# Performance work log

Hardware: AMD Instinct MI355X
Metric: run time of the kernel (lower is better)

## Reference

```python
"""Hybrid diffusion / flow-matching backbone: DEPTH interleaved layers over latent tokens with a context prefix.

Layer i uses token mixer (i mod 2): 0 = multi-scale centred pooling mixer (PoolFormer style),
1 = multi-head latent attention (DeepSeek-V3 style, low-rank q and kv, decoupled 2-D axial rotary key).
Each mixer branch carries a SiLU gate path (Mamba-block style) instead of a separate channel mixer.
Sandwich RMSNorm around every sub-layer, adaLN shift/scale/gate from SiLU(c) (latent) or SiLU(c_ctx) (context).
Context tokens share all layer weights, read only context tokens; latent tokens read context + latent.

Inputs:  x (BATCH, SEQ, D_MODEL), c (BATCH, D_MODEL), ctx (BATCH, CTX_LEN, D_MODEL), c_ctx (D_MODEL,), weights.
Output:  latent stream (BATCH, SEQ, D_MODEL).
"""
import jax, jax.numpy as jnp
from jax import lax

D_MODEL = 2048
BATCH = 8
SEQ = 2048
DEPTH = 2

GRID_W = 64
CTX_LEN = 256
N_MIXERS = 2
N_POOL_LAYERS = (DEPTH + N_MIXERS - 1) // N_MIXERS
N_MLA_LAYERS = DEPTH // N_MIXERS
POOL_WIDTH = D_MODEL
POOL_GROUPS = 4
POOL_GROUP_DIM = POOL_WIDTH // POOL_GROUPS
POOL_WINDOWS = (2, 4, 8, 16)
MLA_HEADS = 16
Q_LORA_RANK = 512
KV_LORA_RANK = 512
QK_NOPE_DIM = 128
QK_ROPE_DIM = 64
V_HEAD_DIM = 128
MLA_WIDTH = MLA_HEADS * V_HEAD_DIM
MLA_IN_WIDTH = Q_LORA_RANK + KV_LORA_RANK + QK_ROPE_DIM + MLA_WIDTH
MLA_SCALE = (QK_NOPE_DIM + QK_ROPE_DIM) ** -0.5
ROPE_BASE = 10000.0
Q_BLOCK = 128
NORM_EPS = 1e-6


def rms_norm(x, g):
    xf = x.astype(jnp.float32)
    y = xf * lax.rsqrt(jnp.mean(xf * xf, axis=-1, keepdims=True) + NORM_EPS)
    return (y * g.astype(jnp.float32)).astype(x.dtype)


def centred_multiscale_pool(u):
    """u (B, L, G, Cg): group g averages over a centred window POOL_WINDOWS[g] (valid positions only),
    via prefix sums, minus the token itself."""
    L = u.shape[1]
    uf = u.astype(jnp.float32)
    cs = jnp.concatenate([jnp.zeros_like(uf[:, :1]), jnp.cumsum(uf, axis=1)], axis=1)
    win = jnp.array(POOL_WINDOWS, dtype=jnp.int32)
    left = win // 2
    right = win - 1 - left
    t = jnp.arange(L, dtype=jnp.int32)[:, None]
    hi = jnp.minimum(t + right + 1, L)
    lo = jnp.maximum(t - left, 0)
    g = jnp.arange(POOL_GROUPS, dtype=jnp.int32)[None, :]
    s = cs[:, hi, g] - cs[:, lo, g]
    mean = s / (hi - lo).astype(jnp.float32)[None, :, :, None]
    return (mean - uf).astype(u.dtype)


def pool_branch(h, w_in, w_grp, b_grp, scale, w_out):
    """h (B, L, D) -> (B, L, D). One sequence (context or latent) pooled on its own."""
    B, L, _ = h.shape
    u, gate = jnp.split(h @ w_in, 2, axis=-1)
    p = centred_multiscale_pool(u.reshape(B, L, POOL_GROUPS, POOL_GROUP_DIM))
    p = jnp.einsum('blgc,gcd->blgd', p, w_grp) + b_grp
    y = p.reshape(B, L, POOL_WIDTH) * scale
    return (y * jax.nn.silu(gate)) @ w_out


def axial_rope_tables(L):
    """2-D axial rotary tables for a flattened grid of ROWS x GRID_W tokens: (L, 2, QK_ROPE_DIM//4)."""
    rows = L // GRID_W
    row = jnp.repeat(jnp.arange(rows, dtype=jnp.float32), GRID_W)
    col = jnp.tile(jnp.arange(GRID_W, dtype=jnp.float32), rows)
    n = QK_ROPE_DIM // 4
    freqs = ROPE_BASE ** (-jnp.arange(n, dtype=jnp.float32) / n)
    ang = jnp.stack([row[:, None] * freqs, col[:, None] * freqs], axis=1)
    return jnp.cos(ang), jnp.sin(ang)


def apply_axial_rope(x, cos, sin):
    """x (..., QK_ROPE_DIM): first half rotated by row angle, second half by column angle."""
    xs = x.reshape(x.shape[:-1] + (2, 2, QK_ROPE_DIM // 4))
    x1, x2 = xs[..., 0, :], xs[..., 1, :]
    cos = cos.astype(x.dtype)
    sin = sin.astype(x.dtype)
    out = jnp.stack([x1 * cos - x2 * sin, x1 * sin + x2 * cos], axis=-2)
    return out.reshape(x.shape)


def mla_project(h, w_in, q_norm, kv_norm, w_uq, w_ukv, rope):
    B, L, _ = h.shape
    proj = h @ w_in
    c_q, c_kv, k_r, gate = jnp.split(
        proj, [Q_LORA_RANK, Q_LORA_RANK + KV_LORA_RANK, Q_LORA_RANK + KV_LORA_RANK + QK_ROPE_DIM], axis=-1)
    q = (rms_norm(c_q, q_norm) @ w_uq).reshape(B, L, MLA_HEADS, QK_NOPE_DIM + QK_ROPE_DIM)
    q_nope, q_rope = q[..., :QK_NOPE_DIM], q[..., QK_NOPE_DIM:]
    kv = (rms_norm(c_kv, kv_norm) @ w_ukv).reshape(B, L, MLA_HEADS, QK_NOPE_DIM + V_HEAD_DIM)
    k_nope, v = kv[..., :QK_NOPE_DIM], kv[..., QK_NOPE_DIM:]
    if rope is not None:
        cos, sin = rope
        q_rope = apply_axial_rope(q_rope, cos[:, None], sin[:, None])
        k_r = apply_axial_rope(k_r, cos, sin)
    return q_nope, q_rope, k_nope, k_r, v, gate


def mla_attend(q_nope, q_rope, k_nope, k_rope, v):
    """q (B, Lq, H, .), k_nope/v (B, Lk, H, .), k_rope (B, Lk, R) -> (B, Lq, H, V)."""
    s = (jnp.einsum('bqhd,bkhd->bhqk', q_nope, k_nope)
         + jnp.einsum('bqhr,bkr->bhqk', q_rope, k_rope)).astype(jnp.float32) * MLA_SCALE
    p = jax.nn.softmax(s, axis=-1).astype(v.dtype)
    return jnp.einsum('bhqk,bkhd->bqhd', p, v)


def blocked_mla_attend(q_nope, q_rope, k_nope, k_rope, v):
    """Sweep Q_BLOCK-query blocks; every block sees all keys. Returns (B, L, H*V)."""
    B, L, H, _ = q_nope.shape
    nb = L // Q_BLOCK
    qn = q_nope.reshape(B, nb, Q_BLOCK, H, QK_NOPE_DIM).transpose(1, 0, 2, 3, 4)
    qr = q_rope.reshape(B, nb, Q_BLOCK, H, QK_ROPE_DIM).transpose(1, 0, 2, 3, 4)
    out = lax.map(lambda qb: mla_attend(qb[0], qb[1], k_nope, k_rope, v), (qn, qr))
    return out.transpose(1, 0, 2, 3, 4).reshape(B, L, H * V_HEAD_DIM)


def mla_branch(h_lat, h_ctx, w_in, q_norm, kv_norm, w_uq, w_ukv, w_out, need_ctx_out):
    L = h_lat.shape[1]
    rope = axial_rope_tables(L)
    qn_l, qr_l, kn_l, kr_l, v_l, g_l = mla_project(h_lat, w_in, q_norm, kv_norm, w_uq, w_ukv, rope)
    qn_c, qr_c, kn_c, kr_c, v_c, g_c = mla_project(h_ctx, w_in, q_norm, kv_norm, w_uq, w_ukv, None)
    kn = jnp.concatenate([kn_c, kn_l], axis=1)
    kr = jnp.concatenate([kr_c, kr_l], axis=1)
    v = jnp.concatenate([v_c, v_l], axis=1)
    o_lat = blocked_mla_attend(qn_l, qr_l, kn, kr, v)
    y_lat = (o_lat * jax.nn.silu(g_l)) @ w_out
    if not need_ctx_out:
        return y_lat, None
    B, Lc = h_ctx.shape[:2]
    o_ctx = mla_attend(qn_c, qr_c, kn_c, kr_c, v_c).reshape(B, Lc, MLA_WIDTH)
    y_ctx = (o_ctx * jax.nn.silu(g_c)) @ w_out
    return y_lat, y_ctx


def setup_inputs(seed: int = 0) -> dict:
    key = jax.random.key(seed)
    ks = jax.random.split(key, 20)
    nrm = jax.random.normal
    f32 = jnp.float32
    return {
        "x": nrm(ks[0], (BATCH, SEQ, D_MODEL), f32),
        "c": nrm(ks[1], (BATCH, D_MODEL), f32),
        "ctx": nrm(ks[2], (BATCH, CTX_LEN, D_MODEL), f32),
        "c_ctx": nrm(ks[3], (D_MODEL,), f32),
        "ada_w": nrm(ks[4], (DEPTH, D_MODEL, 3 * D_MODEL), f32) * D_MODEL ** -0.5,
        "ada_b": nrm(ks[5], (DEPTH, 3 * D_MODEL), f32) * 0.01,
        "pre_norm": 1.0 + 0.1 * nrm(ks[6], (DEPTH, D_MODEL), f32),
        "post_norm": 1.0 + 0.1 * nrm(ks[7], (DEPTH, D_MODEL), f32),
        "pool_w_in": nrm(ks[8], (N_POOL_LAYERS, D_MODEL, 2 * POOL_WIDTH), f32) * D_MODEL ** -0.5,
        "pool_w_grp": nrm(ks[9], (N_POOL_LAYERS, POOL_GROUPS, POOL_GROUP_DIM, POOL_GROUP_DIM), f32) * POOL_GROUP_DIM ** -0.5,
        "pool_b_grp": nrm(ks[10], (N_POOL_LAYERS, POOL_GROUPS, POOL_GROUP_DIM), f32) * 0.01,
        "pool_scale": 1.0 + 0.1 * nrm(ks[11], (N_POOL_LAYERS, POOL_WIDTH), f32),
        "pool_w_out": nrm(ks[12], (N_POOL_LAYERS, POOL_WIDTH, D_MODEL), f32) * POOL_WIDTH ** -0.5,
        "mla_w_in": nrm(ks[13], (N_MLA_LAYERS, D_MODEL, MLA_IN_WIDTH), f32) * D_MODEL ** -0.5,
        "mla_q_norm": 1.0 + 0.1 * nrm(ks[14], (N_MLA_LAYERS, Q_LORA_RANK), f32),
        "mla_kv_norm": 1.0 + 0.1 * nrm(ks[15], (N_MLA_LAYERS, KV_LORA_RANK), f32),
        "mla_w_uq": nrm(ks[16], (N_MLA_LAYERS, Q_LORA_RANK, MLA_HEADS * (QK_NOPE_DIM + QK_ROPE_DIM)), f32) * Q_LORA_RANK ** -0.5,
        "mla_w_ukv": nrm(ks[17], (N_MLA_LAYERS, KV_LORA_RANK, MLA_HEADS * (QK_NOPE_DIM + V_HEAD_DIM)), f32) * KV_LORA_RANK ** -0.5,
        "mla_w_out": nrm(ks[18], (N_MLA_LAYERS, MLA_WIDTH, D_MODEL), f32) * MLA_WIDTH ** -0.5,
    }


def reference(x, c, ctx, c_ctx, ada_w, ada_b, pre_norm, post_norm,
              pool_w_in, pool_w_grp, pool_b_grp, pool_scale, pool_w_out,
              mla_w_in, mla_q_norm, mla_kv_norm, mla_w_uq, mla_w_ukv, mla_w_out):
    for i in range(DEPTH):
        last = i == DEPTH - 1
        j = i // N_MIXERS
        is_pool = (i % N_MIXERS) == 0
        need_ctx_out = not last
        need_ctx_in = need_ctx_out or not is_pool
        shift, scale, gate = jnp.split(jax.nn.silu(c) @ ada_w[i] + ada_b[i], 3, axis=-1)
        h_lat = rms_norm(x, pre_norm[i]) * (1 + scale[:, None]) + shift[:, None]
        h_ctx = None
        gate_c = None
        if need_ctx_in:
            shift_c, scale_c, gate_c = jnp.split(jax.nn.silu(c_ctx) @ ada_w[i] + ada_b[i], 3, axis=-1)
            h_ctx = rms_norm(ctx, pre_norm[i]) * (1 + scale_c) + shift_c
        if is_pool:
            y_lat = pool_branch(h_lat, pool_w_in[j], pool_w_grp[j], pool_b_grp[j], pool_scale[j], pool_w_out[j])
            y_ctx = (pool_branch(h_ctx, pool_w_in[j], pool_w_grp[j], pool_b_grp[j], pool_scale[j], pool_w_out[j])
                     if need_ctx_out else None)
        else:
            y_lat, y_ctx = mla_branch(h_lat, h_ctx, mla_w_in[j], mla_q_norm[j], mla_kv_norm[j],
                                      mla_w_uq[j], mla_w_ukv[j], mla_w_out[j], need_ctx_out)
        x = x + gate[:, None] * rms_norm(y_lat, post_norm[i])
        if need_ctx_out:
            ctx = ctx + gate_c * rms_norm(y_ctx, post_norm[i])
    return x
```

## Files before the change

### kernel.hip

```cpp
#include <hip/hip_runtime.h>
#include <hip/hip_cooperative_groups.h>
#include <hip/hip_bf16.h>
#include <cstdio>
#include <cstdint>
namespace cg = cooperative_groups;

#ifndef MK_N_LAUNCHES
#define MK_N_LAUNCHES 1
#endif

#define LAS __attribute__((address_space(3)))
typedef unsigned short bf16_t;
typedef short bf16x8 __attribute__((ext_vector_type(8)));
typedef short s16x4 __attribute__((ext_vector_type(4)));
typedef float f32x4 __attribute__((ext_vector_type(4)));
typedef float f32x2 __attribute__((ext_vector_type(2)));
typedef float f32x16 __attribute__((ext_vector_type(16)));
typedef unsigned u32x4 __attribute__((ext_vector_type(4)));
typedef unsigned u32x2 __attribute__((ext_vector_type(2)));

constexpr int DM = 2048, NB = 8, SEQ = 2048, CTXL = 256;
constexpr int ML = NB * SEQ, MC = NB * CTXL, MT = ML + MC;
constexpr int NMLA = 3328;
constexpr float EPS = 1e-6f;
constexpr float QSCALE = 0.07216878364870322f * 1.4426950408889634f;

constexpr size_t MiB = 1u << 20;
constexpr size_t WS_MOD = 0;
constexpr size_t WS_SSQ = 512 * 1024;
constexpr size_t WS_BAR = 768 * 1024;
constexpr size_t CTL_ZERO_BYTES = 1 * MiB;
constexpr size_t WS_TAB = 1 * MiB;
constexpr size_t WS_WIN = 2 * MiB, WS_WG = 18 * MiB, WS_WOUT = 20 * MiB, WS_WMLA = 28 * MiB, WS_WUQ = 41 * MiB, WS_WUKV = 44 * MiB, WS_WMO = 48 * MiB;
constexpr size_t WS_H = 64 * MiB, WS_SG = 136 * MiB, WS_Z = 208 * MiB, WS_Y = 280 * MiB, WS_U = 352 * MiB, WS_P = 424 * MiB;
constexpr size_t WS_Q = 352 * MiB, WS_CQ = 448 * MiB, WS_CKV = 466 * MiB, WS_KR = 484 * MiB, WS_KN = WS_H, WS_V = WS_Y;
constexpr size_t WS_END = 496 * MiB;

__device__ __forceinline__ unsigned cvt_pk_bf16(float lo, float hi) { unsigned r; asm volatile("v_cvt_pk_bf16_f32 %0, %1, %2" : "=v"(r) : "v"(lo), "v"(hi)); return r; }
__device__ __forceinline__ float bf_lo(unsigned w) { return __uint_as_float(w << 16); }
__device__ __forceinline__ float bf_hi(unsigned w) { return __uint_as_float(w & 0xffff0000u); }
__device__ __forceinline__ float silu_f(float v) { return v * __builtin_amdgcn_rcpf(1.f + __builtin_amdgcn_exp2f(-1.4426950408889634f * v)); }
__device__ __forceinline__ float wave_sum(float v) {
#pragma unroll
    for (int o = 1; o < 64; o <<= 1) v += __shfl_xor(v, o);
    return v;
}

namespace pg8 {
constexpr int BM = 256, BK = 64, HALF = 128, HTB = HALF * BK * 2, STAGE_BYTES = 8 * HTB, NXCD = 8, WGM = 8;
__host__ __device__ __forceinline__ int lds_byte(int r, int c) { const int st = (r >> 4) * 2 + (c >> 5), rr = r & 15, cc = c & 31, ob = rr * 64 + cc * 2; return st * 1024 + (ob ^ (((ob >> 9) & 1) << 5)); }
__host__ __device__ __forceinline__ void stage_rc(int b, int& R, int& C) { const int st = b / 1024, sb = b % 1024, swz = sb ^ (((sb >> 9) & 1) << 5); R = (st >> 1) * 16 + swz / 64; C = (st & 1) * 32 + (swz % 64) / 2; }
__host__ __device__ __forceinline__ int perm32(int rho) { const int n = rho >> 4, i = rho & 15; return 8 * (i >> 2) + 4 * n + (i & 3); }

struct Unit { int pm, pn; };
struct Gemm { const bf16_t* A; const bf16_t* Bt; int M, N, K, lda, ldb, agrp; };

struct StaticOrder {
    int nM, nN, nwg, G, c;
    __host__ __device__ void init(int M, int N, int G_, int c_) { nM = M / BM; nN = N / BM; nwg = nM * nN; G = G_; c = c_; }
    __host__ __device__ bool next(int i, Unit& u) const {
        const long L = (long)i * G + c; if (L >= nwg) return false;
        int wgid = (int)L; { const int q = nwg / NXCD, r = nwg % NXCD, xcd = wgid % NXCD, off = wgid / NXCD; wgid = (xcd < r ? xcd * (q + 1) : r * (q + 1) + (xcd - r) * q) + off; }
        const int nig = WGM * nN, gid = wgid / nig, fm = gid * WGM, gsz = (nM - fm) < WGM ? (nM - fm) : WGM;
        u.pm = fm + ((wgid % nig) % gsz); u.pn = (wgid % nig) / gsz; return true;
    }
};

template <class Epi>
__device__ __forceinline__ void gemm_phase(LAS unsigned char* lds, const Gemm g, const StaticOrder& S, const Epi& E) {
    const int tid = threadIdx.x, wid = __builtin_amdgcn_readfirstlane(tid >> 6), lane = tid & 63, wr = wid >> 2, wc = wid & 3, fr = lane & 15, fq = lane >> 4;
    const int K = g.K, nt = K / BK;
    unsigned voffA[2], voffB[2];
#pragma unroll
    for (int i = 0; i < 2; ++i) { int R, C; stage_rc(tid * 16 + i * 8192, R, C); const int Rb = Epi::PERM ? ((R & ~31) + perm32(R & 31)) : R;
        voffA[i] = (unsigned)(R * g.lda + C) * 2u; voffB[i] = (unsigned)(Rb * g.ldb + C) * 2u; }
    const size_t kstep = (size_t)(BK * 2);
    const size_t hsA = (size_t)HALF * g.lda * 2, hsB = (size_t)HALF * g.ldb * 2;
    const size_t tsA = 2 * hsA, tsB = 2 * hsB;
    const unsigned ldsw = (unsigned)wid * 1024u;
    const int aoff = lds_byte(wr * 64 + fr, fq * 8), boff = lds_byte(wc * 32 + fr, fq * 8);
#define PG8_SA(b, h) (((b) * 2 + (h)) * HTB)
#define PG8_SB(b, h) ((4 + (b) * 2 + (h)) * HTB)
#define PG8_STAGE(bufoff, gbase, voff) do { _Pragma("unroll") for (int _i = 0; _i < 2; ++_i) \
        __builtin_amdgcn_global_load_lds((const unsigned*)((const char*)(gbase) + (voff)[_i]), (LAS unsigned*)(lds + (bufoff) + ldsw + _i * 8192), 16, 0, 0); } while (0)
#define PG8_LDA(dst, b, h) do { _Pragma("unroll") for (int m = 0; m < 4; ++m) _Pragma("unroll") for (int k = 0; k < 2; ++k) dst[m][k] = *(const LAS bf16x8*)(lds + PG8_SA(b, h) + aoff + m * 2048 + k * 1024); } while (0)
#define PG8_LDB(dst, b, h) do { _Pragma("unroll") for (int n = 0; n < 2; ++n) _Pragma("unroll") for (int k = 0; k < 2; ++k) dst[n][k] = *(const LAS bf16x8*)(lds + PG8_SB(b, h) + boff + n * 2048 + k * 1024); } while (0)
#define PG8_MMA(ai, bj, At, Bt) do { __builtin_amdgcn_s_setprio(1); _Pragma("unroll") for (int m = 0; m < 4; ++m) _Pragma("unroll") for (int n = 0; n < 2; ++n) _Pragma("unroll") for (int k = 0; k < 2; ++k) \
        acc[ai][bj][m][n] = __builtin_amdgcn_mfma_f32_16x16x32_bf16(Bt[n][k], At[m][k], acc[ai][bj][m][n], 0, 0, 0); __builtin_amdgcn_s_setprio(0); } while (0)
#define PG8_WAIT_V(n) asm volatile("s_waitcnt vmcnt(" #n ")" ::: "memory")
#define PG8_WAIT_L(n) asm volatile("s_waitcnt lgkmcnt(" #n ")" ::: "memory")
#define PG8_BAR __builtin_amdgcn_s_barrier()
#define PG8_SCHED __builtin_amdgcn_sched_barrier(0)
#define PG8_AOFF(u) ((g.agrp > 0) ? (size_t)((u).pn / g.agrp) * (size_t)K * 2 : (size_t)0)
    Unit cur, nxt; int ui = 0;
    if (!S.next(0, cur)) return;
    f32x4 acc[2][2][4][2];
#pragma unroll
    for (int a = 0; a < 2; ++a)
#pragma unroll
        for (int b = 0; b < 2; ++b)
#pragma unroll
            for (int m = 0; m < 4; ++m)
#pragma unroll
                for (int n = 0; n < 2; ++n) acc[a][b][m][n] = (f32x4){0.f, 0.f, 0.f, 0.f};
    bf16x8 At[4][2], B0[2][2], B1[2][2];
    const char* cA = (const char*)g.A + (size_t)cur.pm * tsA + PG8_AOFF(cur); const char* cB = (const char*)g.Bt + (size_t)cur.pn * tsB;
    PG8_STAGE(PG8_SB(0, 0), cB, voffB); PG8_STAGE(PG8_SB(0, 1), cB + hsB, voffB); PG8_STAGE(PG8_SA(0, 0), cA, voffA); PG8_STAGE(PG8_SA(0, 1), cA + hsA, voffA);
    if (wr == 1) PG8_BAR;
    PG8_WAIT_V(2); PG8_BAR;
    PG8_STAGE(PG8_SB(1, 0), cB + kstep, voffB); PG8_STAGE(PG8_SA(1, 0), cA + kstep, voffA); PG8_STAGE(PG8_SB(1, 1), cB + hsB + kstep, voffB);
    PG8_WAIT_V(6); PG8_BAR;
    for (;;) {
        const bool has_next = S.next(ui + 1, nxt);
        const char* nA = has_next ? (const char*)g.A + (size_t)nxt.pm * tsA + PG8_AOFF(nxt) : cA; const char* nB = has_next ? (const char*)g.Bt + (size_t)nxt.pn * tsB : cB;
        for (int t = 0; t < nt; t += 2) {
            const bool last = (t == nt - 2);
            const char* a1 = cA + (size_t)(t + 1) * kstep;
            const char* a2 = last ? nA : cA + (size_t)(t + 2) * kstep; const char* b2 = last ? nB : cB + (size_t)(t + 2) * kstep;
            const char* a3 = a2 + kstep; const char* b3 = b2 + kstep;
            PG8_LDB(B0, 0, 0); PG8_LDB(B1, 0, 1); PG8_SCHED; PG8_LDA(At, 0, 0); PG8_STAGE(PG8_SA(1, 1), a1 + hsA, voffA);
            PG8_WAIT_V(8); PG8_WAIT_L(0); PG8_BAR; PG8_MMA(0, 0, At, B0); PG8_MMA(0, 1, At, B1); PG8_BAR; PG8_SCHED;
            PG8_LDA(At, 0, 1); PG8_STAGE(PG8_SB(0, 0), b2, voffB); PG8_STAGE(PG8_SB(0, 1), b2 + hsB, voffB); PG8_STAGE(PG8_SA(0, 0), a2, voffA);
            PG8_WAIT_V(8); PG8_WAIT_L(0); PG8_BAR; PG8_MMA(1, 0, At, B0); PG8_MMA(1, 1, At, B1); PG8_BAR; PG8_SCHED;
            PG8_LDB(B0, 1, 0); PG8_LDB(B1, 1, 1); PG8_SCHED; PG8_LDA(At, 1, 0); PG8_STAGE(PG8_SA(0, 1), a2 + hsA, voffA);
            PG8_WAIT_V(8); PG8_WAIT_L(0); PG8_BAR; PG8_MMA(0, 0, At, B0); PG8_MMA(0, 1, At, B1); PG8_BAR; PG8_SCHED;
            PG8_LDA(At, 1, 1); PG8_STAGE(PG8_SB(1, 0), b3, voffB); PG8_STAGE(PG8_SB(1, 1), b3 + hsB, voffB); PG8_STAGE(PG8_SA(1, 0), a3, voffA);
            PG8_WAIT_V(8); PG8_WAIT_L(0); PG8_BAR; PG8_MMA(1, 0, At, B0); PG8_MMA(1, 1, At, B1); PG8_BAR; PG8_SCHED;
        }
        if (wr == 0) PG8_BAR;
        E(acc, cur, wr, wc, fr, fq);
        if (!has_next) break;
#pragma unroll
        for (int a = 0; a < 2; ++a)
#pragma unroll
            for (int b = 0; b < 2; ++b)
#pragma unroll
                for (int m = 0; m < 4; ++m)
#pragma unroll
                    for (int n = 0; n < 2; ++n) acc[a][b][m][n] = (f32x4){0.f, 0.f, 0.f, 0.f};
        cur = nxt; cA = nA; cB = nB; ++ui;
        if (wr == 1) PG8_BAR;
    }
    PG8_WAIT_V(0);
    PG8_BAR;
#undef PG8_SA
#undef PG8_SB
#undef PG8_STAGE
#undef PG8_LDA
#undef PG8_LDB
#undef PG8_MMA
#undef PG8_WAIT_V
#undef PG8_WAIT_L
#undef PG8_BAR
#undef PG8_SCHED
#undef PG8_AOFF
}

__device__ __forceinline__ u32x4 pack8(f32x4 v0, f32x4 v1) { u32x4 w; w.x = cvt_pk_bf16(v0[0], v0[1]); w.y = cvt_pk_bf16(v0[2], v0[3]); w.z = cvt_pk_bf16(v1[0], v1[1]); w.w = cvt_pk_bf16(v1[2], v1[3]); return w; }
__device__ __forceinline__ f32x4 silu4(f32x4 v) { return (f32x4){silu_f(v[0]), silu_f(v[1]), silu_f(v[2]), silu_f(v[3])}; }

struct EpiPlain {
    static constexpr bool PERM = true;
    bf16_t* O; int ldc;
    __device__ __forceinline__ void operator()(const f32x4 (&acc)[2][2][4][2], const Unit& u, int wr, int wc, int fr, int fq) const {
        const int row0 = u.pm * BM + wr * 64 + fr, col0 = u.pn * BM + wc * 32 + 8 * fq;
#pragma unroll
        for (int ai = 0; ai < 2; ++ai)
#pragma unroll
            for (int m = 0; m < 4; ++m) { bf16_t* rowp = O + (size_t)(row0 + ai * HALF + m * 16) * ldc + col0;
#pragma unroll
                for (int bj = 0; bj < 2; ++bj) *(u32x4*)(rowp + bj * HALF) = pack8(acc[ai][bj][m][0], acc[ai][bj][m][1]); }
    }
};
struct EpiPoolIn {
    static constexpr bool PERM = true;
    bf16_t* U; bf16_t* SG;
    __device__ __forceinline__ void operator()(const f32x4 (&acc)[2][2][4][2], const Unit& u, int wr, int wc, int fr, int fq) const {
        const int t = u.pn >> 3; bf16_t* base = t ? SG : U;
        const int row0 = u.pm * BM + wr * 64 + fr, col0 = (u.pn & 7) * BM + wc * 32 + 8 * fq;
#pragma unroll
        for (int ai = 0; ai < 2; ++ai)
#pragma unroll
            for (int m = 0; m < 4; ++m) { bf16_t* rowp = base + (size_t)(row0 + ai * HALF + m * 16) * DM + col0;
#pragma unroll
                for (int bj = 0; bj < 2; ++bj) { f32x4 v0 = acc[ai][bj][m][0], v1 = acc[ai][bj][m][1];
                    if (t) { v0 = silu4(v0); v1 = silu4(v1); }
                    *(u32x4*)(rowp + bj * HALF) = pack8(v0, v1); } }
    }
};
struct EpiGrp {
    static constexpr bool PERM = true;
    const bf16_t* SG; bf16_t* Z; const float* bias; const float* scale;
    __device__ __forceinline__ void operator()(const f32x4 (&acc)[2][2][4][2], const Unit& u, int wr, int wc, int fr, int fq) const {
        const int row0 = u.pm * BM + wr * 64 + fr, col0 = u.pn * BM + wc * 32 + 8 * fq;
        f32x4 bv[2][2], sv[2][2];
#pragma unroll
        for (int bj = 0; bj < 2; ++bj)
#pragma unroll
            for (int n = 0; n < 2; ++n) { bv[bj][n] = *(const f32x4*)(bias + col0 + bj * HALF + 4 * n); sv[bj][n] = *(const f32x4*)(scale + col0 + bj * HALF + 4 * n); }
#pragma unroll
        for (int ai = 0; ai < 2; ++ai)
#pragma unroll
            for (int m = 0; m < 4; ++m) { const size_t off = (size_t)(row0 + ai * HALF + m * 16) * DM + col0;
#pragma unroll
                for (int bj = 0; bj < 2; ++bj) { const u32x4 gw = *(const u32x4*)(SG + off + bj * HALF);
                    f32x4 v0 = (acc[ai][bj][m][0] + bv[bj][0]) * sv[bj][0], v1 = (acc[ai][bj][m][1] + bv[bj][1]) * sv[bj][1];
                    v0 = v0 * (f32x4){bf_lo(gw.x), bf_hi(gw.x), bf_lo(gw.y), bf_hi(gw.y)}; v1 = v1 * (f32x4){bf_lo(gw.z), bf_hi(gw.z), bf_lo(gw.w), bf_hi(gw.w)};
                    *(u32x4*)(Z + off + bj * HALF) = pack8(v0, v1); } }
    }
};
struct EpiMlaIn {
    static constexpr bool PERM = true;
    bf16_t *CQ, *CKV, *KR, *SG; float* ssq; const f32x2* tab;
    __device__ __forceinline__ void operator()(const f32x4 (&acc)[2][2][4][2], const Unit& u, int wr, int wc, int fr, int fq) const {
        const int pn = u.pn, row0 = u.pm * BM + wr * 64 + fr;
        if (pn < 4) {
            bf16_t* base = pn < 2 ? CQ : CKV; float* ss = ssq + (pn < 2 ? 0 : MT);
            const int col0 = (pn & 1) * BM + wc * 32 + 8 * fq;
#pragma unroll
            for (int ai = 0; ai < 2; ++ai)
#pragma unroll
                for (int m = 0; m < 4; ++m) { const int row = row0 + ai * HALF + m * 16; bf16_t* rowp = base + (size_t)row * 512 + col0; float s = 0.f;
#pragma unroll
                    for (int bj = 0; bj < 2; ++bj) { const f32x4 v0 = acc[ai][bj][m][0], v1 = acc[ai][bj][m][1];
                        s += (v0[0] * v0[0] + v0[1] * v0[1]) + (v0[2] * v0[2] + v0[3] * v0[3]) + (v1[0] * v1[0] + v1[1] * v1[1]) + (v1[2] * v1[2] + v1[3] * v1[3]);
                        *(u32x4*)(rowp + bj * HALF) = pack8(v0, v1); }
                    s += __shfl_xor(s, 16); s += __shfl_xor(s, 32);
                    if (fq == 0) atomicAdd(ss + row, s); }
        } else if (pn < 12) {
            if (u.pm < ML / BM) {
                const int col0 = (pn - 4) * BM + wc * 32 + 8 * fq;
#pragma unroll
                for (int ai = 0; ai < 2; ++ai)
#pragma unroll
                    for (int m = 0; m < 4; ++m) { bf16_t* rowp = SG + (size_t)(row0 + ai * HALF + m * 16) * DM + col0;
#pragma unroll
                        for (int bj = 0; bj < 2; ++bj) *(u32x4*)(rowp + bj * HALF) = pack8(silu4(acc[ai][bj][m][0]), silu4(acc[ai][bj][m][1])); }
            }
        } else {
            if (wc < 2) {
                const bool lat = u.pm < ML / BM;
#pragma unroll
                for (int ai = 0; ai < 2; ++ai)
#pragma unroll
                    for (int m = 0; m < 4; ++m) { const int row = row0 + ai * HALF + m * 16;
                        f32x4 v0 = acc[ai][0][m][0], v1 = acc[ai][0][m][1];
                        if (lat) {
                            const int t = row & (SEQ - 1), pos = wc == 0 ? (t >> 6) : (t & 63);
                            const f32x2* tp = tab + pos * 16 + 8 * (fq & 1);
                            f32x4 p0, p1;
#pragma unroll
                            for (int j = 0; j < 4; ++j) { p0[j] = __shfl_xor(v0[j], 32); p1[j] = __shfl_xor(v1[j], 32); }
                            const bool first = fq < 2;
#pragma unroll
                            for (int j = 0; j < 4; ++j) { const f32x2 c0 = tp[j], c1 = tp[4 + j];
                                v0[j] = first ? (v0[j] * c0.x - p0[j] * c0.y) : (p0[j] * c0.y + v0[j] * c0.x);
                                v1[j] = first ? (v1[j] * c1.x - p1[j] * c1.y) : (p1[j] * c1.y + v1[j] * c1.x); }
                        }
                        *(u32x4*)(KR + (size_t)row * 64 + wc * 32 + 8 * fq) = pack8(v0, v1); }
            }
        }
    }
};
struct EpiQ {
    static constexpr bool PERM = false;
    bf16_t* Q; const float* ssq; const f32x2* tab;
    __device__ __forceinline__ void operator()(const f32x4 (&acc)[2][2][4][2], const Unit& u, int wr, int wc, int fr, int fq) const {
        const int row0 = u.pm * BM + wr * 64 + fr;
#pragma unroll
        for (int ai = 0; ai < 2; ++ai)
#pragma unroll
            for (int m = 0; m < 4; ++m) { const int row = row0 + ai * HALF + m * 16; const float rs = __builtin_amdgcn_rsqf(ssq[row] * (1.f / 512.f) + EPS) * QSCALE; const int t = row & (SEQ - 1);
#pragma unroll
                for (int bj = 0; bj < 2; ++bj) { const int gcol = u.pn * 8 + bj * 4 + wc, hg = gcol % 6;
                    f32x4 x1 = acc[ai][bj][m][0] * rs, x2 = acc[ai][bj][m][1] * rs;
                    if (hg >= 4) { const int pos = hg == 4 ? (t >> 6) : (t & 63); const f32x2* tp = tab + pos * 16 + 4 * fq;
#pragma unroll
                        for (int j = 0; j < 4; ++j) { const f32x2 cs = tp[j]; const float a = x1[j], b = x2[j]; x1[j] = a * cs.x - b * cs.y; x2[j] = a * cs.y + b * cs.x; } }
                    bf16_t* p = Q + (size_t)row * 3072 + gcol * 32 + 4 * fq;
                    u32x2 w0, w1; w0.x = cvt_pk_bf16(x1[0], x1[1]); w0.y = cvt_pk_bf16(x1[2], x1[3]); w1.x = cvt_pk_bf16(x2[0], x2[1]); w1.y = cvt_pk_bf16(x2[2], x2[3]);
                    *(u32x2*)p = w0; *(u32x2*)(p + 16) = w1; } }
    }
};
struct EpiKV {
    static constexpr bool PERM = true;
    bf16_t* KN; bf16_t* V; const float* ssq;
    __device__ __forceinline__ void operator()(const f32x4 (&acc)[2][2][4][2], const Unit& u, int wr, int wc, int fr, int fq) const {
        const int row0 = u.pm * BM + wr * 64 + fr, col0 = u.pn * 128 + wc * 32 + 8 * fq;
#pragma unroll
        for (int ai = 0; ai < 2; ++ai)
#pragma unroll
            for (int m = 0; m < 4; ++m) { const int row = row0 + ai * HALF + m * 16; const float rs = __builtin_amdgcn_rsqf(ssq[row] * (1.f / 512.f) + EPS);
                *(u32x4*)(KN + (size_t)row * DM + col0) = pack8(acc[ai][0][m][0] * rs, acc[ai][0][m][1] * rs);
                *(u32x4*)(V + (size_t)row * DM + col0) = pack8(acc[ai][1][m][0] * rs, acc[ai][1][m][1] * rs); }
    }
};
}

namespace att {
constexpr int NW = 8, QBLK = 32, KVBLK = 64, NT = (CTXL + SEQ) / KVBLK;
constexpr int SHM_V = KVBLK * 128 * 2, SHM_K = KVBLK * 192 * 2;
constexpr int NQREG = 6, SHM_QR = (12 - NQREG) * 8192, SHM_ATTN = 2 * SHM_V + 2 * SHM_K + NW * 64 * 4 + SHM_QR;
constexpr float THRL = 8.f * 1.4426950408889634f;
#define KSWZ(row, colB) ((row) * 384 + ((colB) ^ (((row) & 7) << 4)))
#define SBAR() __builtin_amdgcn_sched_barrier(0)
__device__ __forceinline__ int crow(int r, int hi) { return (r & 3) + 8 * (r >> 2) + 4 * hi; }
__device__ __forceinline__ void partialSM(f32x16& p0, f32x16& p1, float& m_reg, float& mn, float& alpha) {
  float pmax = p0[0];
#pragma unroll
  for (int r = 1; r < 16; ++r) pmax = fmaxf(pmax, p0[r]);
#pragma unroll
  for (int r = 0; r < 16; ++r) pmax = fmaxf(pmax, p1[r]);
  { auto rr = __builtin_amdgcn_permlane32_swap(__float_as_uint(pmax), __float_as_uint(pmax), false, false);
    pmax = fmaxf(__uint_as_float(rr[0]), __uint_as_float(rr[1])); }
  if (__builtin_expect(__all(pmax - m_reg <= THRL), 1)) { mn = m_reg; alpha = 1.f; }
  else { mn = fmaxf(m_reg, pmax); alpha = __builtin_amdgcn_exp2f(m_reg - mn); m_reg = mn; }
#pragma unroll
  for (int r = 0; r < 16; ++r) p0[r] = p0[r] - mn;
#pragma unroll
  for (int r = 0; r < 16; ++r) p1[r] = p1[r] - mn;
#pragma unroll
  for (int r = 0; r < 16; ++r) p0[r] = __builtin_amdgcn_exp2f(p0[r]);
}
__device__ __forceinline__ void finishSM(f32x16& p0, f32x16& p1, float alpha, float& l_reg, bf16x8& pa0, bf16x8& pa1, bf16x8& pa2, bf16x8& pa3) {
#pragma unroll
  for (int r = 0; r < 16; ++r) p1[r] = __builtin_amdgcn_exp2f(p1[r]);
  float ps = 0;
#pragma unroll
  for (int r = 0; r < 16; ++r) ps += p0[r];
#pragma unroll
  for (int r = 0; r < 16; ++r) ps += p1[r];
  { auto rr = __builtin_amdgcn_permlane32_swap(__float_as_uint(ps), __float_as_uint(ps), false, false);
    ps = __uint_as_float(rr[0]) + __uint_as_float(rr[1]); }
  l_reg = l_reg * alpha + ps;
#define PK4(P, BASE, OUT) do { unsigned a0 = cvt_pk_bf16(P[BASE + 0], P[BASE + 1]), a1 = cvt_pk_bf16(P[BASE + 2], P[BASE + 3]);   \
    unsigned b0 = cvt_pk_bf16(P[BASE + 4], P[BASE + 5]), b1 = cvt_pk_bf16(P[BASE + 6], P[BASE + 7]);                              \
    auto r0 = __builtin_amdgcn_permlane32_swap(a0, b0, false, false); auto r1 = __builtin_amdgcn_permlane32_swap(a1, b1, false, false); \
    u32x4 w = {r0[0], r1[0], r0[1], r1[1]}; OUT = *reinterpret_cast<bf16x8*>(&w); } while (0)
  PK4(p0, 0, pa0); PK4(p0, 8, pa1); PK4(p1, 0, pa2); PK4(p1, 8, pa3);
#undef PK4
}
__device__ __forceinline__ void qkt(f32x16& p0, f32x16& p1, const char* Ks, const bf16x8* qr, const char* Qr, int r32, int hi) {
  p0 = f32x16{}; p1 = f32x16{};
#pragma unroll
  for (int d0 = 0; d0 < 12; ++d0) { const int cb = (d0 * 16 + hi * 8) * 2;
    bf16x8 b0 = *reinterpret_cast<const bf16x8*>(Ks + KSWZ(r32, cb));
    bf16x8 b1 = *reinterpret_cast<const bf16x8*>(Ks + KSWZ(32 + r32, cb));
    const bf16x8 qf = d0 < NQREG ? qr[d0 < NQREG ? d0 : 0] : *reinterpret_cast<const bf16x8*>(Qr + (d0 - NQREG) * 8192);
    p0 = __builtin_amdgcn_mfma_f32_32x32x16_bf16(b0, qf, p0, 0, 0, 0);
    p1 = __builtin_amdgcn_mfma_f32_32x32x16_bf16(b1, qf, p1, 0, 0, 0); }
}
__device__ __forceinline__ int v_st(int k, int c) { const int kk = (k & ~0xC) | ((k & 4) << 1) | ((k & 8) >> 1); return ((kk >> 3) * 4 + (c >> 5)) * 512 + ((kk & 7) * 32 + (c & 31)) * 2; }
__device__ __forceinline__ int v_rd_base(int lane) { return ((lane & 3) << 3) | (((lane >> 2) & 3) << 6) | (((lane >> 4) & 1) << 5) | (((lane >> 5) & 1) << 8); }
constexpr int v_rd_off(int d0, int ks, int half) { return d0 * 512 + ks * 4096 + half * 2048; }
template <int OFF> __device__ __forceinline__ s16x4 tr_read(int vb) {
  s16x4 r; asm volatile("ds_read_b64_tr_b16 %0, %1 offset:%2" : "=&v"(r) : "v"(vb), "i"(OFF) : "memory"); return r;
}
template <int D0> __device__ __forceinline__ void pv_one(f32x16& od, int vb, bf16x8 pa0, bf16x8 pa1, bf16x8 pa2, bf16x8 pa3) {
  const s16x4 l0 = tr_read<v_rd_off(D0, 0, 0)>(vb), h0 = tr_read<v_rd_off(D0, 0, 1)>(vb), l1 = tr_read<v_rd_off(D0, 1, 0)>(vb), h1 = tr_read<v_rd_off(D0, 1, 1)>(vb);
  const s16x4 l2 = tr_read<v_rd_off(D0, 2, 0)>(vb), h2 = tr_read<v_rd_off(D0, 2, 1)>(vb), l3 = tr_read<v_rd_off(D0, 3, 0)>(vb), h3 = tr_read<v_rd_off(D0, 3, 1)>(vb);
  asm volatile("s_waitcnt lgkmcnt(0)" ::: "memory"); SBAR();
#define PK(L, H) (bf16x8){L[0], L[1], L[2], L[3], H[0], H[1], H[2], H[3]}
  od = __builtin_amdgcn_mfma_f32_32x32x16_bf16(pa0, PK(l0, h0), od, 0, 0, 0);
  od = __builtin_amdgcn_mfma_f32_32x32x16_bf16(pa1, PK(l1, h1), od, 0, 0, 0);
  od = __builtin_amdgcn_mfma_f32_32x32x16_bf16(pa2, PK(l2, h2), od, 0, 0, 0);
  od = __builtin_amdgcn_mfma_f32_32x32x16_bf16(pa3, PK(l3, h3), od, 0, 0, 0);
#undef PK
}
__device__ __forceinline__ void pv_d0(f32x16* o, int vb, bf16x8 pa0, bf16x8 pa1, bf16x8 pa2, bf16x8 pa3) {
  pv_one<0>(o[0], vb, pa0, pa1, pa2, pa3); pv_one<1>(o[1], vb, pa0, pa1, pa2, pa3); pv_one<2>(o[2], vb, pa0, pa1, pa2, pa3); pv_one<3>(o[3], vb, pa0, pa1, pa2, pa3);
}
__device__ __forceinline__ void attn_unit(const bf16_t* __restrict__ Q, const bf16_t* __restrict__ KN, const bf16_t* __restrict__ KR, const bf16_t* __restrict__ V,
                                          const bf16_t* __restrict__ SG, bf16_t* __restrict__ Z, int b, int h, int q0, char* lds) {
  const int tid = threadIdx.x, wid = tid >> 6, lane = tid & 63, r32 = lane & 31, hi = lane >> 5;
  char* V_lds = lds; char* K_lds = lds + 2 * SHM_V;
  float* wsf = (float*)(lds + 2 * SHM_V + 2 * SHM_K) + wid * 64; float* li_l = wsf; float* al_l = wsf + 32;
  char* Qr = lds + 2 * SHM_V + 2 * SHM_K + NW * 64 * 4 + tid * 16;
  float m_reg = -1e30f, l_reg = 0; f32x16 o[4] = {}; bf16x8 qr[NQREG];
  const bf16_t* Qw = Q + (size_t)(q0 + wid * QBLK + r32) * 3072 + h * 192 + hi * 8;
  __syncthreads();
#pragma unroll
  for (int d0 = 0; d0 < NQREG; ++d0) qr[d0] = *reinterpret_cast<const bf16x8*>(Qw + d0 * 16);
#pragma unroll
  for (int d0 = NQREG; d0 < 12; ++d0) *reinterpret_cast<bf16x8*>(Qr + (d0 - NQREG) * 8192) = *reinterpret_cast<const bf16x8*>(Qw + d0 * 16);
  const int sr = tid >> 4, sc = (tid & 15) * 8, vst0 = v_st(sr, sc), vst1 = v_st(32 + sr, sc);
  const int rr = tid >> 3, rc = (tid & 7) * 8;
  const int vb0 = (int)(uintptr_t)V_lds + v_rd_base(lane);
  const bf16_t* KNh = KN + h * 128 + sc; const bf16_t* Vh = V + h * 128 + sc; const bf16_t* KRh = KR + rc;
  bf16x8 vs0, vs1, ks0, ks1, kr0;
#define KROW(j) ((j) < 4 ? ML + b * CTXL + (j) * KVBLK : b * SEQ + ((j) - 4) * KVBLK)
#define SLOAD(j) do { const int rb_ = KROW(j); vs0 = *reinterpret_cast<const bf16x8*>(Vh + (size_t)(rb_ + sr) * DM); vs1 = *reinterpret_cast<const bf16x8*>(Vh + (size_t)(rb_ + 32 + sr) * DM); \
    ks0 = *reinterpret_cast<const bf16x8*>(KNh + (size_t)(rb_ + sr) * DM); ks1 = *reinterpret_cast<const bf16x8*>(KNh + (size_t)(rb_ + 32 + sr) * DM); \
    kr0 = *reinterpret_cast<const bf16x8*>(KRh + (size_t)(rb_ + rr) * 64); } while (0)
#define SWRITE(bb) do { *(bf16x8*)(V_lds + (bb) * SHM_V + vst0) = vs0; *(bf16x8*)(V_lds + (bb) * SHM_V + vst1) = vs1; const int kc = sc * 2;               \
    *(bf16x8*)(K_lds + (bb) * SHM_K + KSWZ(sr, kc)) = ks0; *(bf16x8*)(K_lds + (bb) * SHM_K + KSWZ(32 + sr, kc)) = ks1;                       \
    *(bf16x8*)(K_lds + (bb) * SHM_K + KSWZ(rr, 256 + rc * 2)) = kr0; } while (0)
#define SWAIT() asm volatile("s_waitcnt vmcnt(0)" ::: "memory")
#define RESC(a) do { if (__any((a) < 1.f)) { if (hi == 0) al_l[r32] = (a); asm volatile("s_waitcnt lgkmcnt(0)" ::: "memory"); \
    _Pragma("unroll") for (int d = 0; d < 4; ++d) _Pragma("unroll") for (int r = 0; r < 16; ++r) o[d][r] *= al_l[crow(r, hi)]; } } while (0)
  f32x16 pA0, pA1, pB0, pB1; float mnA, mnB, alA, alB; bf16x8 pa0, pa1, pa2, pa3;
  SLOAD(0); SWAIT(); SWRITE(0); __syncthreads();
  qkt(pA0, pA1, K_lds, qr, Qr, r32, hi); partialSM(pA0, pA1, m_reg, mnA, alA);
  SLOAD(1);
  SWAIT(); SWRITE(1); __syncthreads();
  for (int j = 1; j + 1 < NT; j += 2) {
    SBAR(); qkt(pB0, pB1, K_lds + SHM_K, qr, Qr, r32, hi);
    finishSM(pA0, pA1, alA, l_reg, pa0, pa1, pa2, pa3); SBAR();
    SLOAD(j + 1); SBAR();
    pv_d0(o, vb0, pa0, pa1, pa2, pa3); partialSM(pB0, pB1, m_reg, mnB, alB);
    __syncthreads(); SWAIT(); SWRITE(0);
    RESC(alB); __syncthreads();
    SBAR(); qkt(pA0, pA1, K_lds, qr, Qr, r32, hi);
    finishSM(pB0, pB1, alB, l_reg, pa0, pa1, pa2, pa3); SBAR();
    SLOAD(j + 2); SBAR();
    pv_d0(o, vb0 + SHM_V, pa0, pa1, pa2, pa3); partialSM(pA0, pA1, m_reg, mnA, alA);
    __syncthreads(); SWAIT(); SWRITE(1);
    RESC(alA); __syncthreads();
  }
  SBAR(); qkt(pB0, pB1, K_lds + SHM_K, qr, Qr, r32, hi);
  finishSM(pA0, pA1, alA, l_reg, pa0, pa1, pa2, pa3); SBAR();
  pv_d0(o, vb0, pa0, pa1, pa2, pa3); partialSM(pB0, pB1, m_reg, mnB, alB);
  __syncthreads(); RESC(alB);
  finishSM(pB0, pB1, alB, l_reg, pa0, pa1, pa2, pa3); SBAR();
  pv_d0(o, vb0 + SHM_V, pa0, pa1, pa2, pa3);
  if (hi == 0) li_l[r32] = l_reg; asm volatile("s_waitcnt lgkmcnt(0)" ::: "memory");
  float rli[16];
#pragma unroll
  for (int r = 0; r < 16; ++r) rli[r] = __builtin_amdgcn_rcpf(li_l[crow(r, hi)]);
  const size_t ob = (size_t)(q0 + wid * QBLK) * DM + h * 128 + r32;
#pragma unroll
  for (int r = 0; r < 16; ++r) { const size_t orow = ob + (size_t)crow(r, hi) * DM;
#pragma unroll
    for (int d0 = 0; d0 < 4; ++d0) { const float g = __uint_as_float((unsigned)SG[orow + d0 * 32] << 16); const float z = o[d0][r] * rli[r] * g;
      Z[orow + d0 * 32] = (bf16_t)(cvt_pk_bf16(z, 0.f) & 0xffffu); } }
#undef KROW
#undef SLOAD
#undef SWRITE
#undef SWAIT
#undef RESC
}
}


#define XB_TMO      128
#define XB_XCNT(j)  (256  + 64 * (j))
#define XB_XSUB(j)  (1280 + 64 * (j))
#define XB_XGEN(j)  (2304 + 64 * (j))
#define XB_TOP      3328
#define XB_TOPGEN   3392
#define XCD_BAR_WORDS 3456
#define XB_SPIN_CAP (1u << 22)
__device__ __forceinline__ unsigned xb_ld(unsigned* p)              { return __hip_atomic_load(p, __ATOMIC_RELAXED, __HIP_MEMORY_SCOPE_AGENT); }
__device__ __forceinline__ unsigned xb_add(unsigned* p, unsigned v) { return __hip_atomic_fetch_add(p, v, __ATOMIC_RELAXED, __HIP_MEMORY_SCOPE_AGENT); }
__device__ __forceinline__ unsigned xb_xcc_id() { return (unsigned)__builtin_amdgcn_s_getreg((3 << 11) | 20) & 0xFu; }
#define XB_SPIN(cond, bar) do { unsigned _sp = 0; while (cond) { __builtin_amdgcn_s_sleep(1); \
    if ((++_sp & 255u) == 0u) { if (xb_ld(&(bar)[XB_TMO])) break; if (_sp > XB_SPIN_CAP) { atomicAdd(&(bar)[XB_TMO], 1u); break; } } } } while (0)
struct XcdBarrier { unsigned* bar; unsigned x; volatile LAS unsigned* st; };
__device__ __forceinline__ XcdBarrier xcd_barrier_post(unsigned* bar, volatile LAS unsigned* st) {
    XcdBarrier b; b.bar = bar; b.x = xb_xcc_id(); b.st = st;
    if (threadIdx.x == 0) (void)xb_add(&bar[XB_XCNT(b.x)], 1u);
    return b;
}
__device__ __forceinline__ void xcd_barrier_complete(unsigned* bar, unsigned x, unsigned& nloc, unsigned& nx) {
    const unsigned G = gridDim.x;
    unsigned sum, cnt, mine, sp = 0u;
    for (;;) {
        sum = 0u; cnt = 0u; mine = 0u;
#pragma unroll
        for (unsigned j = 0; j < 16; ++j) { const unsigned c = xb_ld(&bar[XB_XCNT(j)]); sum += c; cnt += (c > 0u) ? 1u : 0u; mine = (j == x) ? c : mine; }
        if (sum == G) break;
        __builtin_amdgcn_s_sleep(1);
        if ((++sp & 255u) == 0u) { if (xb_ld(&bar[XB_TMO])) break; if (sp > XB_SPIN_CAP) { atomicAdd(&bar[XB_TMO], 1u); break; } }
    }
    nloc = mine > 0u ? mine : 1u; nx = cnt > 0u ? cnt : 1u;
}
__device__ __forceinline__ void xcd_barrier(const XcdBarrier& b) {
    asm volatile("s_waitcnt vmcnt(0)" ::: "memory");
    __syncthreads();
    if (threadIdx.x == 0) {
        unsigned* bar = b.bar;
        __builtin_amdgcn_s_waitcnt(0);
        unsigned nloc = b.st[0], nx = b.st[1];
        if (nloc == 0u) { xcd_barrier_complete(bar, b.x, nloc, nx); b.st[0] = nloc; b.st[1] = nx; }
        const unsigned old = xb_add(&bar[XB_XSUB(b.x)], 1u);
        const unsigned gen = old / nloc;
        if (old + 1u == (gen + 1u) * nloc) {
            __builtin_amdgcn_fence(__ATOMIC_RELEASE, "agent");
            asm volatile("s_waitcnt vmcnt(0)" ::: "memory");
            const unsigned og = xb_add(&bar[XB_TOP], 1u);
            const unsigned tg = og / nx;
            if (og + 1u == (tg + 1u) * nx) xb_add(&bar[XB_TOPGEN], 1u);
            else XB_SPIN(xb_ld(&bar[XB_TOPGEN]) == tg, bar);
            __builtin_amdgcn_fence(__ATOMIC_ACQUIRE, "agent");
            xb_add(&bar[XB_XGEN(b.x)], 1u);
            asm volatile("s_waitcnt vmcnt(0)" ::: "memory");
        } else {
            XB_SPIN(xb_ld(&bar[XB_XGEN(b.x)]) == gen, bar);
            __builtin_amdgcn_fence(__ATOMIC_ACQUIRE, "agent");
            asm volatile("s_waitcnt vmcnt(0)" ::: "memory");
        }
    }
    __syncthreads();
}
constexpr int NWAVES = 8;
constexpr int LDS_BYTES = 147456;
constexpr int N_PHASES = 12;
constexpr int MISC_OFF = 135168;

struct Args { const float* in[19]; float* out; unsigned char* ws; int ph_lo, ph_hi; };

struct Frame {
    LAS unsigned char* lds;
    int tid, lane, wave, gw, NGW, G;
    unsigned char* ws;
};

__device__ __forceinline__ void tr_item(const float* W, int K, int N, bf16_t* WT, const float* gk, LAS float* scr, int item, int lane, bool mla_reorder = false) {
    const int nblk = N / 32, kb = item / nblk, nb = item % nblk, k0 = 64 * kb, n0 = 32 * nb;
    const int d0 = mla_reorder ? (nb < 32 ? n0 : (nb < 34 ? n0 + 2048 : n0 - 64)) : n0;
#pragma unroll 8
    for (int i = 0; i < 32; ++i) { const int kk = 2 * i + (lane >> 5); float v = W[(size_t)(k0 + kk) * N + n0 + (lane & 31)]; if (gk) v *= gk[k0 + kk]; scr[kk * 33 + (lane & 31)] = v; }
    asm volatile("s_waitcnt lgkmcnt(0)" ::: "memory");
    const int c = lane & 7;
#pragma unroll
    for (int j = 0; j < 4; ++j) { const int n = (lane >> 3) + 8 * j; const LAS float* s = scr + (8 * c) * 33 + n;
        u32x4 o; o.x = cvt_pk_bf16(s[0 * 33], s[1 * 33]); o.y = cvt_pk_bf16(s[2 * 33], s[3 * 33]); o.z = cvt_pk_bf16(s[4 * 33], s[5 * 33]); o.w = cvt_pk_bf16(s[6 * 33], s[7 * 33]);
        *(u32x4*)(WT + (size_t)(d0 + n) * K + k0 + 8 * c) = o; }
    asm volatile("s_waitcnt lgkmcnt(0)" ::: "memory");
}

__device__ __forceinline__ void gemv_item(const float* c, const float* c_ctx, const float* ada_w, const float* ada_b, float* mod, int it, int lane) {
    const int l = it / 768, rem = it % 768, kc = rem / 24, cgp = rem % 24, k0 = kc * 64;
    float s[9];
#pragma unroll
    for (int r = 0; r < 8; ++r) s[r] = silu_f(c[r * DM + k0 + lane]);
    s[8] = silu_f(c_ctx[k0 + lane]);
    const float* W = ada_w + (size_t)l * DM * 6144 + (size_t)k0 * 6144 + cgp * 256 + lane * 4;
    f32x4 acc[9];
#pragma unroll
    for (int r = 0; r < 9; ++r) acc[r] = (f32x4){0.f, 0.f, 0.f, 0.f};
#pragma unroll 8
    for (int kk = 0; kk < 64; ++kk) { const f32x4 w = *(const f32x4*)(W + (size_t)kk * 6144);
#pragma unroll
        for (int r = 0; r < 9; ++r) { const float sk = __uint_as_float(__builtin_amdgcn_readlane(__float_as_uint(s[r]), kk)); acc[r] += w * sk; } }
    const int col = cgp * 256 + lane * 4;
    f32x4 bv = (f32x4){0.f, 0.f, 0.f, 0.f};
    if (kc == 0) bv = *(const f32x4*)(ada_b + l * 6144 + col);
#pragma unroll
    for (int r = 0; r < 9; ++r) { float* m = mod + (size_t)(l * 9 + r) * 6144 + col;
#pragma unroll
        for (int j = 0; j < 4; ++j) atomicAdd(m + j, acc[r][j] + bv[j]); }
}

__device__ __forceinline__ void load_row_f32(const float* p, int lane, f32x4 (&v)[8]) {
#pragma unroll
    for (int j = 0; j < 8; ++j) v[j] = *(const f32x4*)(p + 4 * lane + 256 * j);
}
__device__ __forceinline__ float sumsq8(const f32x4 (&v)[8]) {
    float s = 0.f;
#pragma unroll
    for (int j = 0; j < 8; ++j) s += (v[j][0] * v[j][0] + v[j][1] * v[j][1]) + (v[j][2] * v[j][2] + v[j][3] * v[j][3]);
    return wave_sum(s);
}
__device__ __forceinline__ void modulate_store(const f32x4 (&v)[8], float rstd, const float* pn, const float* modr, bf16_t* orow, int lane) {
#pragma unroll
    for (int j = 0; j < 8; ++j) { const int col = 4 * lane + 256 * j;
        const f32x4 g = *(const f32x4*)(pn + col), sh = *(const f32x4*)(modr + col), sc = *(const f32x4*)(modr + DM + col);
        const f32x4 hh = v[j] * rstd * g * (sc + 1.f) + sh;
        u32x2 w; w.x = cvt_pk_bf16(hh[0], hh[1]); w.y = cvt_pk_bf16(hh[2], hh[3]);
        *(u32x2*)(orow + col) = w; }
}

__global__ void __launch_bounds__(NWAVES * 64, 2) mk_fwd(Args args) {
    extern __shared__ __attribute__((aligned(16))) unsigned char lds[];
    cg::grid_group grid = cg::this_grid();
    Frame F;
    F.lds = (LAS unsigned char*)lds;
    F.tid = threadIdx.x; F.lane = F.tid & 63; F.wave = __builtin_amdgcn_readfirstlane(F.tid >> 6);
    F.G = gridDim.x; F.gw = blockIdx.x * NWAVES + F.wave; F.NGW = F.G * NWAVES; F.ws = args.ws;
    unsigned char* ws = args.ws;
    const int lo = args.ph_lo, hi = args.ph_hi;
#ifndef PHASE_MASK
#define PHASE_MASK 0xFFF
#endif
#define IN(k) (((PHASE_MASK >> (k)) & 1) && lo <= (k) && (k) < hi)
#define SEAM(k) do { if (IN(k) && IN((k) + 1)) { if ((k) == 0) grid.sync(); else xcd_barrier(bar); } } while (0)
    volatile LAS unsigned* MISC = (volatile LAS unsigned*)(F.lds + MISC_OFF);
    if (F.tid < 16) MISC[F.tid] = 0u;
    __syncthreads();
    XcdBarrier bar; bar.bar = (unsigned*)(args.ws + WS_BAR); bar.x = 0; bar.st = MISC;
    if (hi - lo > 1) bar = xcd_barrier_post((unsigned*)(args.ws + WS_BAR), MISC);
    const float* x = args.in[0]; const float* c = args.in[1]; const float* ctx = args.in[2]; const float* c_ctx = args.in[3];
    const float* ada_w = args.in[4]; const float* ada_b = args.in[5]; const float* pre_norm = args.in[6]; const float* post_norm = args.in[7];
    float* mod = (float*)(ws + WS_MOD); float* ssq = (float*)(ws + WS_SSQ); f32x2* tab = (f32x2*)(ws + WS_TAB);
    bf16_t* WIN = (bf16_t*)(ws + WS_WIN); bf16_t* WG = (bf16_t*)(ws + WS_WG); bf16_t* WOUT = (bf16_t*)(ws + WS_WOUT); bf16_t* WMLA = (bf16_t*)(ws + WS_WMLA);
    bf16_t* WUQ = (bf16_t*)(ws + WS_WUQ); bf16_t* WUKV = (bf16_t*)(ws + WS_WUKV); bf16_t* WMO = (bf16_t*)(ws + WS_WMO);
    bf16_t* H = (bf16_t*)(ws + WS_H); bf16_t* SG = (bf16_t*)(ws + WS_SG); bf16_t* Z = (bf16_t*)(ws + WS_Z); bf16_t* Y = (bf16_t*)(ws + WS_Y);
    bf16_t* U = (bf16_t*)(ws + WS_U); bf16_t* P = (bf16_t*)(ws + WS_P); bf16_t* Q = (bf16_t*)(ws + WS_Q); bf16_t* CQ = (bf16_t*)(ws + WS_CQ);
    bf16_t* CKV = (bf16_t*)(ws + WS_CKV); bf16_t* KR = (bf16_t*)(ws + WS_KR); bf16_t* KN = (bf16_t*)(ws + WS_KN); bf16_t* V = (bf16_t*)(ws + WS_V);
    const int NTHR = F.G * NWAVES * 64;
#define FRESH() int gtid; do { int t_ = threadIdx.x; asm volatile("" : "+v"(t_)); F.tid = t_; F.lane = t_ & 63; gtid = blockIdx.x * (NWAVES * 64) + t_; (void)gtid; } while (0)

    if (IN(0)) { FRESH();
        LAS float* scr = (LAS float*)(F.lds + F.wave * 16384);
        constexpr int I_GEMV = 2 * 32 * 24;
        constexpr int I_WIN = 32 * 128, I_WG = 4 * 8 * 16, I_WOUT = 32 * 64, I_WMLA = 32 * 98, I_WUQ = 8 * 96, I_WUKV = 8 * 128, I_WMO = 32 * 64;
        constexpr int NITEMS = I_GEMV + I_WIN + I_WG + I_WOUT + I_WMLA + I_WUQ + I_WUKV + I_WMO;
        for (int it = F.gw; it < NITEMS; it += F.NGW) {
            int r = it;
            if (r < I_GEMV) { gemv_item(c, c_ctx, ada_w, ada_b, mod, r, F.lane); continue; } r -= I_GEMV;
            if (r < I_WIN) { tr_item(args.in[8], DM, 4096, WIN, nullptr, scr, r, F.lane); continue; } r -= I_WIN;
            if (r < I_WG) { const int g = r / 128; tr_item(args.in[9] + (size_t)g * 512 * 512, 512, 512, WG + (size_t)g * 512 * 512, nullptr, scr, r % 128, F.lane); continue; } r -= I_WG;
            if (r < I_WOUT) { tr_item(args.in[12], DM, DM, WOUT, nullptr, scr, r, F.lane); continue; } r -= I_WOUT;
            if (r < I_WMLA) { tr_item(args.in[13], DM, 3136, WMLA, nullptr, scr, r, F.lane, true); continue; } r -= I_WMLA;
            if (r < I_WUQ) { tr_item(args.in[16], 512, 3072, WUQ, args.in[14], scr, r, F.lane); continue; } r -= I_WUQ;
            if (r < I_WUKV) { tr_item(args.in[17], 512, 4096, WUKV, args.in[15], scr, r, F.lane); continue; } r -= I_WUKV;
            tr_item(args.in[18], DM, DM, WMO, nullptr, scr, r, F.lane);
        }
        for (int i = gtid; i < (NMLA - 3136) * DM / 8; i += NTHR) *(u32x4*)(WMLA + (size_t)3136 * DM + (size_t)i * 8) = (u32x4){0u, 0u, 0u, 0u};
        if (gtid < 1024) { const int pos = gtid >> 4, i = gtid & 15; const float fr = powf(10000.f, -(float)i / 16.f); const float ang = (float)pos * fr; float sn, cs; sincosf(ang, &sn, &cs); tab[gtid] = (f32x2){cs, sn}; }
    }
    SEAM(0);
    if (IN(1)) { FRESH();
        for (int row = F.gw; row < MT; row += F.NGW) {
            const bool lat = row < ML; const float* src = lat ? x + (size_t)row * DM : ctx + (size_t)(row - ML) * DM; const int r = lat ? row / SEQ : 8;
            f32x4 v[8]; load_row_f32(src, F.lane, v);
            const float rstd = __builtin_amdgcn_rsqf(sumsq8(v) * (1.f / DM) + EPS);
            modulate_store(v, rstd, pre_norm, mod + (size_t)r * 6144, H + (size_t)row * DM, F.lane);
        }
    }
    SEAM(1);
    if (IN(2)) {
        pg8::Gemm g{H, WIN, MT, 4096, DM, DM, DM, 0}; pg8::StaticOrder S; S.init(MT, 4096, F.G, (int)blockIdx.x);
        pg8::EpiPoolIn E{U, SG};
        pg8::gemm_phase<pg8::EpiPoolIn>(F.lds, g, S, E);
    }
    SEAM(2);
    if (IN(3)) { FRESH();
        for (int item = gtid; item < (MT / 16) * 256; item += NTHR) {
            const int cc = item & 255, row0 = (item >> 8) * 16;
            int base, L; if (row0 < ML) { base = row0 & ~(SEQ - 1); L = SEQ; } else { base = ML + ((row0 - ML) & ~(CTXL - 1)); L = CTXL; }
            const int t0 = row0 - base, gidx = cc >> 6, win = 2 << gidx, left = win >> 1, right = win - 1 - left;
            const bf16_t* Ub = U + (size_t)base * DM + cc * 8; bf16_t* Pb = P + (size_t)base * DM + cc * 8;
            float S8[8];
#pragma unroll
            for (int e = 0; e < 8; ++e) S8[e] = 0.f;
            const int ta = t0 - left < 0 ? 0 : t0 - left, tb = t0 + right > L - 1 ? L - 1 : t0 + right;
            for (int t = ta; t <= tb; ++t) { const u32x4 w = *(const u32x4*)(Ub + (size_t)t * DM);
                S8[0] += bf_lo(w.x); S8[1] += bf_hi(w.x); S8[2] += bf_lo(w.y); S8[3] += bf_hi(w.y); S8[4] += bf_lo(w.z); S8[5] += bf_hi(w.z); S8[6] += bf_lo(w.w); S8[7] += bf_hi(w.w); }
#pragma unroll 4
            for (int i = 0; i < 16; ++i) { const int t = t0 + i; const int lo_ = t - left < 0 ? 0 : t - left, hi_ = t + right + 1 > L ? L : t + right + 1;
                const float inv = 1.f / (float)(hi_ - lo_);
                const u32x4 w = *(const u32x4*)(Ub + (size_t)t * DM);
                u32x4 o; o.x = cvt_pk_bf16(S8[0] * inv - bf_lo(w.x), S8[1] * inv - bf_hi(w.x)); o.y = cvt_pk_bf16(S8[2] * inv - bf_lo(w.y), S8[3] * inv - bf_hi(w.y));
                o.z = cvt_pk_bf16(S8[4] * inv - bf_lo(w.z), S8[5] * inv - bf_hi(w.z)); o.w = cvt_pk_bf16(S8[6] * inv - bf_lo(w.w), S8[7] * inv - bf_hi(w.w));
                *(u32x4*)(Pb + (size_t)t * DM) = o;
                const int tn = t + 1 + right, to = t - left;
                if (tn < L) { const u32x4 a = *(const u32x4*)(Ub + (size_t)tn * DM);
                    S8[0] += bf_lo(a.x); S8[1] += bf_hi(a.x); S8[2] += bf_lo(a.y); S8[3] += bf_hi(a.y); S8[4] += bf_lo(a.z); S8[5] += bf_hi(a.z); S8[6] += bf_lo(a.w); S8[7] += bf_hi(a.w); }
                if (to >= 0) { const u32x4 a = *(const u32x4*)(Ub + (size_t)to * DM);
                    S8[0] -= bf_lo(a.x); S8[1] -= bf_hi(a.x); S8[2] -= bf_lo(a.y); S8[3] -= bf_hi(a.y); S8[4] -= bf_lo(a.z); S8[5] -= bf_hi(a.z); S8[6] -= bf_lo(a.w); S8[7] -= bf_hi(a.w); }
            }
        }
    }
    SEAM(3);
    if (IN(4)) {
        pg8::Gemm g{P, WG, MT, DM, 512, DM, 512, 2}; pg8::StaticOrder S; S.init(MT, DM, F.G, (int)blockIdx.x);
        pg8::EpiGrp E{SG, Z, args.in[10], args.in[11]};
        pg8::gemm_phase<pg8::EpiGrp>(F.lds, g, S, E);
    }
    SEAM(4);
    if (IN(5)) {
        pg8::Gemm g{Z, WOUT, MT, DM, DM, DM, DM, 0}; pg8::StaticOrder S; S.init(MT, DM, F.G, (int)blockIdx.x);
        pg8::EpiPlain E{Y, DM};
        pg8::gemm_phase<pg8::EpiPlain>(F.lds, g, S, E);
    }
    SEAM(5);
    if (IN(6)) { FRESH();
        for (int row = F.gw; row < MT; row += F.NGW) {
            const bool lat = row < ML; const float* src = lat ? x + (size_t)row * DM : ctx + (size_t)(row - ML) * DM; const int r = lat ? row / SEQ : 8;
            f32x4 v[8], y[8]; load_row_f32(src, F.lane, v);
            const bf16_t* yr = Y + (size_t)row * DM;
#pragma unroll
            for (int j = 0; j < 8; ++j) { const u32x2 w = *(const u32x2*)(yr + 4 * F.lane + 256 * j); y[j] = (f32x4){bf_lo(w.x), bf_hi(w.x), bf_lo(w.y), bf_hi(w.y)}; }
            const float rsy = __builtin_amdgcn_rsqf(sumsq8(y) * (1.f / DM) + EPS);
            const float* m0 = mod + (size_t)r * 6144;
#pragma unroll
            for (int j = 0; j < 8; ++j) { const int col = 4 * F.lane + 256 * j; const f32x4 gt = *(const f32x4*)(m0 + 2 * DM + col), pn = *(const f32x4*)(post_norm + col);
                v[j] = v[j] + gt * (y[j] * rsy * pn);
                if (lat) *(f32x4*)(args.out + (size_t)row * DM + col) = v[j]; }
            const float rstd = __builtin_amdgcn_rsqf(sumsq8(v) * (1.f / DM) + EPS);
            modulate_store(v, rstd, pre_norm + DM, mod + (size_t)(9 + r) * 6144, H + (size_t)row * DM, F.lane);
        }
    }
    SEAM(6);
    if (IN(7)) {
        pg8::Gemm g{H, WMLA, MT, NMLA, DM, DM, DM, 0}; pg8::StaticOrder S; S.init(MT, NMLA, F.G, (int)blockIdx.x);
        pg8::EpiMlaIn E{CQ, CKV, KR, SG, ssq, tab};
        pg8::gemm_phase<pg8::EpiMlaIn>(F.lds, g, S, E);
    }
    SEAM(7);
    if (IN(8)) {
        { pg8::Gemm g{CQ, WUQ, ML, 3072, 512, 512, 512, 0}; pg8::StaticOrder S; S.init(ML, 3072, F.G, (int)blockIdx.x);
          pg8::EpiQ E{Q, ssq, tab};
          pg8::gemm_phase<pg8::EpiQ>(F.lds, g, S, E); }
        { pg8::Gemm g{CKV, WUKV, MT, 4096, 512, 512, 512, 0}; pg8::StaticOrder S; S.init(MT, 4096, F.G, (int)blockIdx.x);
          pg8::EpiKV E{KN, V, ssq + MT};
          pg8::gemm_phase<pg8::EpiKV>(F.lds, g, S, E); }
    }
    SEAM(8);
    if (IN(9)) {
        const int bx = blockIdx.x, vcu = (F.G % 8 == 0) ? (bx % 8) * (F.G / 8) + bx / 8 : bx;
        for (int un = vcu; un < NB * 16 * (SEQ / 256); un += F.G) {
            const int qb = un & 7, h = (un >> 3) & 15, b = un >> 7;
            att::attn_unit(Q, KN, KR, V, SG, Z, b, h, b * SEQ + qb * 256, (char*)lds);
        }
    }
    SEAM(9);
    if (IN(10)) {
        pg8::Gemm g{Z, WMO, ML, DM, DM, DM, DM, 0}; pg8::StaticOrder S; S.init(ML, DM, F.G, (int)blockIdx.x);
        pg8::EpiPlain E{Y, DM};
        pg8::gemm_phase<pg8::EpiPlain>(F.lds, g, S, E);
    }
    SEAM(10);
    if (IN(11)) { FRESH();
        for (int row = F.gw; row < ML; row += F.NGW) {
            const int r = row / SEQ;
            f32x4 v[8], y[8]; load_row_f32(args.out + (size_t)row * DM, F.lane, v);
            const bf16_t* yr = Y + (size_t)row * DM;
#pragma unroll
            for (int j = 0; j < 8; ++j) { const u32x2 w = *(const u32x2*)(yr + 4 * F.lane + 256 * j); y[j] = (f32x4){bf_lo(w.x), bf_hi(w.x), bf_lo(w.y), bf_hi(w.y)}; }
            const float rsy = __builtin_amdgcn_rsqf(sumsq8(y) * (1.f / DM) + EPS);
            const float* m1 = mod + (size_t)(9 + r) * 6144;
#pragma unroll
            for (int j = 0; j < 8; ++j) { const int col = 4 * F.lane + 256 * j; const f32x4 gt = *(const f32x4*)(m1 + 2 * DM + col), pn = *(const f32x4*)(post_norm + DM + col);
                *(f32x4*)(args.out + (size_t)row * DM + col) = v[j] + gt * (y[j] * rsy * pn); }
        }
    }
#undef IN
#undef SEAM
}

extern "C" void kernel_launch(void* const* d_in, const int* in_sizes, int n_in, void* d_out, int out_size, void* d_ws, size_t ws_size, hipStream_t stream) {
    static int grid = 0;
    if (grid == 0) {
        if (n_in != 19 || out_size != ML * DM || ws_size < WS_END) { fprintf(stderr, "kernel_launch: unexpected shapes (n_in %d out %d ws %zu)\n", n_in, out_size, ws_size); grid = -1; return; }
        int dev = 0, cus = 0, per_cu = 0;
        hipGetDevice(&dev); hipDeviceGetAttribute(&cus, hipDeviceAttributeMultiprocessorCount, dev);
        if (hipFuncSetAttribute((const void*)mk_fwd, hipFuncAttributeMaxDynamicSharedMemorySize, LDS_BYTES) != hipSuccess) { fprintf(stderr, "kernel_launch: hipFuncSetAttribute failed\n"); grid = -1; return; }
        hipOccupancyMaxActiveBlocksPerMultiprocessor(&per_cu, (const void*)mk_fwd, NWAVES * 64, LDS_BYTES);
        (void)hipGetLastError();
        if (per_cu < 1) per_cu = 1;
        grid = cus * 1;
        (void)per_cu;
    }
    if (grid < 0) return;
    hipMemsetAsync((char*)d_ws, 0, CTL_ZERO_BYTES, stream);
    Args a{};
    for (int i = 0; i < 19; ++i) a.in[i] = (const float*)d_in[i];
    a.out = (float*)d_out; a.ws = (unsigned char*)d_ws;
#if MK_N_LAUNCHES == 1
    a.ph_lo = 0; a.ph_hi = N_PHASES;
    void* kargs[] = {&a};
    hipError_t e = hipLaunchCooperativeKernel((const void*)mk_fwd, dim3(grid), dim3(NWAVES * 64), kargs, LDS_BYTES, stream);
    if (e != hipSuccess) fprintf(stderr, "cooperative launch failed: %s (grid %d)\n", hipGetErrorString(e), grid);
#else
    for (int p = 0; p < N_PHASES; ++p) { a.ph_lo = p; a.ph_hi = p + 1; hipLaunchKernelGGL(mk_fwd, dim3(grid), dim3(NWAVES * 64), LDS_BYTES, stream, a); }
#endif
}
```

Baseline: 1.936 ms.

## Pipeline MLA attention with async LDS DMA ring and batch row-wise phases

Replaces the per-unit attention loop with a persistent phase that streams K/V tiles into a three-slot LDS ring using direct global-to-LDS loads, split between wave halves, and carries the pipeline across units. Q is now kept fully in registers by default, K fragments are software-prefetched in QK^T, and V transposed reads are double-buffered. The output epilogue is staged through LDS so the gated stores are coalesced. The pool phase is templated per window size, and the residual phases handle several rows per wave to raise memory-level parallelism. LDS use grows to 160 KB and register pressure rises, which risks lower occupancy and spills.

```diff
diff --git a/kernel.hip b/kernel.hip
--- a/kernel.hip
+++ b/kernel.hip
@@ -300,7 +300,10 @@
 namespace att {
 constexpr int NW = 8, QBLK = 32, KVBLK = 64, NT = (CTXL + SEQ) / KVBLK;
 constexpr int SHM_V = KVBLK * 128 * 2, SHM_K = KVBLK * 192 * 2;
-constexpr int NQREG = 6, SHM_QR = (12 - NQREG) * 8192, SHM_ATTN = 2 * SHM_V + 2 * SHM_K + NW * 64 * 4 + SHM_QR;
+#ifndef ATT_NQREG
+#define ATT_NQREG 12
+#endif
+constexpr int NQREG = ATT_NQREG, SHM_QR = (12 - NQREG) * 8192, SHM_ATTN = 3 * SHM_V + 3 * SHM_K + NW * 64 * 4 + SHM_QR + NW * 4096;
 constexpr float THRL = 8.f * 1.4426950408889634f;
 #define KSWZ(row, colB) ((row) * 384 + ((colB) ^ (((row) & 7) << 4)))
 #define SBAR() __builtin_amdgcn_sched_barrier(0)
@@ -340,15 +343,20 @@
   PK4(p0, 0, pa0); PK4(p0, 8, pa1); PK4(p1, 0, pa2); PK4(p1, 8, pa3);
 #undef PK4
 }
-__device__ __forceinline__ void qkt(f32x16& p0, f32x16& p1, const char* Ks, const bf16x8* qr, const char* Qr, int r32, int hi) {
+__device__ __forceinline__ void qkt(f32x16& p0, f32x16& p1, const char* Ks, const bf16x8* qr, const char* Qr, int kbase) {
   p0 = f32x16{}; p1 = f32x16{};
-#pragma unroll
-  for (int d0 = 0; d0 < 12; ++d0) { const int cb = (d0 * 16 + hi * 8) * 2;
-    bf16x8 b0 = *reinterpret_cast<const bf16x8*>(Ks + KSWZ(r32, cb));
-    bf16x8 b1 = *reinterpret_cast<const bf16x8*>(Ks + KSWZ(32 + r32, cb));
+  const char* kb = Ks + kbase;
+  bf16x8 k0[3], k1[3];
+#define KLD(d) do { k0[(d) % 3] = *reinterpret_cast<const bf16x8*>(kb + (d) * 512); k1[(d) % 3] = *reinterpret_cast<const bf16x8*>(kb + 12288 + (d) * 512); } while (0)
+  KLD(0); KLD(1);
+#pragma unroll
+  for (int d0 = 0; d0 < 12; ++d0) {
+    if (d0 + 2 < 12) KLD(d0 + 2);
     const bf16x8 qf = d0 < NQREG ? qr[d0 < NQREG ? d0 : 0] : *reinterpret_cast<const bf16x8*>(Qr + (d0 - NQREG) * 8192);
-    p0 = __builtin_amdgcn_mfma_f32_32x32x16_bf16(b0, qf, p0, 0, 0, 0);
-    p1 = __builtin_amdgcn_mfma_f32_32x32x16_bf16(b1, qf, p1, 0, 0, 0); }
+    p0 = __builtin_amdgcn_mfma_f32_32x32x16_bf16(k0[d0 % 3], qf, p0, 0, 0, 0);
+    p1 = __builtin_amdgcn_mfma_f32_32x32x16_bf16(k1[d0 % 3], qf, p1, 0, 0, 0);
+    SBAR(); }
+#undef KLD
 }
 __device__ __forceinline__ int v_st(int k, int c) { const int kk = (k & ~0xC) | ((k & 4) << 1) | ((k & 8) >> 1); return ((kk >> 3) * 4 + (c >> 5)) * 512 + ((kk & 7) * 32 + (c & 31)) * 2; }
 __device__ __forceinline__ int v_rd_base(int lane) { return ((lane & 3) << 3) | (((lane >> 2) & 3) << 6) | (((lane >> 4) & 1) << 5) | (((lane >> 5) & 1) << 8); }
@@ -356,87 +364,125 @@
 template <int OFF> __device__ __forceinline__ s16x4 tr_read(int vb) {
   s16x4 r; asm volatile("ds_read_b64_tr_b16 %0, %1 offset:%2" : "=&v"(r) : "v"(vb), "i"(OFF) : "memory"); return r;
 }
-template <int D0> __device__ __forceinline__ void pv_one(f32x16& od, int vb, bf16x8 pa0, bf16x8 pa1, bf16x8 pa2, bf16x8 pa3) {
-  const s16x4 l0 = tr_read<v_rd_off(D0, 0, 0)>(vb), h0 = tr_read<v_rd_off(D0, 0, 1)>(vb), l1 = tr_read<v_rd_off(D0, 1, 0)>(vb), h1 = tr_read<v_rd_off(D0, 1, 1)>(vb);
-  const s16x4 l2 = tr_read<v_rd_off(D0, 2, 0)>(vb), h2 = tr_read<v_rd_off(D0, 2, 1)>(vb), l3 = tr_read<v_rd_off(D0, 3, 0)>(vb), h3 = tr_read<v_rd_off(D0, 3, 1)>(vb);
-  asm volatile("s_waitcnt lgkmcnt(0)" ::: "memory"); SBAR();
+struct VFrag { s16x4 l0, h0, l1, h1, l2, h2, l3, h3; };
+template <int D0> __device__ __forceinline__ void v_read8(VFrag& f, int vb) {
+  f.l0 = tr_read<v_rd_off(D0, 0, 0)>(vb); f.h0 = tr_read<v_rd_off(D0, 0, 1)>(vb); f.l1 = tr_read<v_rd_off(D0, 1, 0)>(vb); f.h1 = tr_read<v_rd_off(D0, 1, 1)>(vb);
+  f.l2 = tr_read<v_rd_off(D0, 2, 0)>(vb); f.h2 = tr_read<v_rd_off(D0, 2, 1)>(vb); f.l3 = tr_read<v_rd_off(D0, 3, 0)>(vb); f.h3 = tr_read<v_rd_off(D0, 3, 1)>(vb);
+}
+__device__ __forceinline__ void pv_mma(f32x16& od, const VFrag& f, bf16x8 pa0, bf16x8 pa1, bf16x8 pa2, bf16x8 pa3) {
 #define PK(L, H) (bf16x8){L[0], L[1], L[2], L[3], H[0], H[1], H[2], H[3]}
-  od = __builtin_amdgcn_mfma_f32_32x32x16_bf16(pa0, PK(l0, h0), od, 0, 0, 0);
-  od = __builtin_amdgcn_mfma_f32_32x32x16_bf16(pa1, PK(l1, h1), od, 0, 0, 0);
-  od = __builtin_amdgcn_mfma_f32_32x32x16_bf16(pa2, PK(l2, h2), od, 0, 0, 0);
-  od = __builtin_amdgcn_mfma_f32_32x32x16_bf16(pa3, PK(l3, h3), od, 0, 0, 0);
+  od = __builtin_amdgcn_mfma_f32_32x32x16_bf16(pa0, PK(f.l0, f.h0), od, 0, 0, 0);
+  od = __builtin_amdgcn_mfma_f32_32x32x16_bf16(pa1, PK(f.l1, f.h1), od, 0, 0, 0);
+  od = __builtin_amdgcn_mfma_f32_32x32x16_bf16(pa2, PK(f.l2, f.h2), od, 0, 0, 0);
+  od = __builtin_amdgcn_mfma_f32_32x32x16_bf16(pa3, PK(f.l3, f.h3), od, 0, 0, 0);
 #undef PK
 }
 __device__ __forceinline__ void pv_d0(f32x16* o, int vb, bf16x8 pa0, bf16x8 pa1, bf16x8 pa2, bf16x8 pa3) {
-  pv_one<0>(o[0], vb, pa0, pa1, pa2, pa3); pv_one<1>(o[1], vb, pa0, pa1, pa2, pa3); pv_one<2>(o[2], vb, pa0, pa1, pa2, pa3); pv_one<3>(o[3], vb, pa0, pa1, pa2, pa3);
-}
-__device__ __forceinline__ void attn_unit(const bf16_t* __restrict__ Q, const bf16_t* __restrict__ KN, const bf16_t* __restrict__ KR, const bf16_t* __restrict__ V,
-                                          const bf16_t* __restrict__ SG, bf16_t* __restrict__ Z, int b, int h, int q0, char* lds) {
-  const int tid = threadIdx.x, wid = tid >> 6, lane = tid & 63, r32 = lane & 31, hi = lane >> 5;
-  char* V_lds = lds; char* K_lds = lds + 2 * SHM_V;
-  float* wsf = (float*)(lds + 2 * SHM_V + 2 * SHM_K) + wid * 64; float* li_l = wsf; float* al_l = wsf + 32;
-  char* Qr = lds + 2 * SHM_V + 2 * SHM_K + NW * 64 * 4 + tid * 16;
-  float m_reg = -1e30f, l_reg = 0; f32x16 o[4] = {}; bf16x8 qr[NQREG];
-  const bf16_t* Qw = Q + (size_t)(q0 + wid * QBLK + r32) * 3072 + h * 192 + hi * 8;
-  __syncthreads();
-#pragma unroll
-  for (int d0 = 0; d0 < NQREG; ++d0) qr[d0] = *reinterpret_cast<const bf16x8*>(Qw + d0 * 16);
-#pragma unroll
-  for (int d0 = NQREG; d0 < 12; ++d0) *reinterpret_cast<bf16x8*>(Qr + (d0 - NQREG) * 8192) = *reinterpret_cast<const bf16x8*>(Qw + d0 * 16);
-  const int sr = tid >> 4, sc = (tid & 15) * 8, vst0 = v_st(sr, sc), vst1 = v_st(32 + sr, sc);
-  const int rr = tid >> 3, rc = (tid & 7) * 8;
+  VFrag fa, fb;
+  v_read8<0>(fa, vb); v_read8<1>(fb, vb);
+  asm volatile("s_waitcnt lgkmcnt(8)" ::: "memory"); SBAR(); pv_mma(o[0], fa, pa0, pa1, pa2, pa3); SBAR();
+  v_read8<2>(fa, vb);
+  asm volatile("s_waitcnt lgkmcnt(8)" ::: "memory"); SBAR(); pv_mma(o[1], fb, pa0, pa1, pa2, pa3); SBAR();
+  v_read8<3>(fb, vb);
+  asm volatile("s_waitcnt lgkmcnt(8)" ::: "memory"); SBAR(); pv_mma(o[2], fa, pa0, pa1, pa2, pa3); SBAR();
+  asm volatile("s_waitcnt lgkmcnt(0)" ::: "memory"); SBAR(); pv_mma(o[3], fb, pa0, pa1, pa2, pa3); SBAR();
+}
+constexpr int SLOT_K = SHM_K, SLOT_V = SHM_V, RING_BYTES = 3 * (SLOT_K + SLOT_V);
+constexpr int NUNITS = NB * 16 * (SEQ / 256);
+__device__ __forceinline__ void attn_phase(const bf16_t* __restrict__ Q, const bf16_t* __restrict__ KN, const bf16_t* __restrict__ KR, const bf16_t* __restrict__ V,
+                                           const bf16_t* __restrict__ SG, bf16_t* __restrict__ Z, int vcu, int G, char* lds, LAS unsigned char* ldsl) {
+  const int tid = threadIdx.x, wid = __builtin_amdgcn_readfirstlane(tid >> 6), lane = tid & 63, r32 = lane & 31, hi = lane >> 5;
+  char* K_lds = lds; char* V_lds = lds + 3 * SLOT_K;
+  float* wsf = (float*)(lds + RING_BYTES) + wid * 64; float* li_l = wsf; float* al_l = wsf + 32;
+  char* Qr = lds + RING_BYTES + NW * 64 * 4 + tid * 16;
   const int vb0 = (int)(uintptr_t)V_lds + v_rd_base(lane);
-  const bf16_t* KNh = KN + h * 128 + sc; const bf16_t* Vh = V + h * 128 + sc; const bf16_t* KRh = KR + rc;
-  bf16x8 vs0, vs1, ks0, ks1, kr0;
-#define KROW(j) ((j) < 4 ? ML + b * CTXL + (j) * KVBLK : b * SEQ + ((j) - 4) * KVBLK)
-#define SLOAD(j) do { const int rb_ = KROW(j); vs0 = *reinterpret_cast<const bf16x8*>(Vh + (size_t)(rb_ + sr) * DM); vs1 = *reinterpret_cast<const bf16x8*>(Vh + (size_t)(rb_ + 32 + sr) * DM); \
-    ks0 = *reinterpret_cast<const bf16x8*>(KNh + (size_t)(rb_ + sr) * DM); ks1 = *reinterpret_cast<const bf16x8*>(KNh + (size_t)(rb_ + 32 + sr) * DM); \
-    kr0 = *reinterpret_cast<const bf16x8*>(KRh + (size_t)(rb_ + rr) * 64); } while (0)
-#define SWRITE(bb) do { *(bf16x8*)(V_lds + (bb) * SHM_V + vst0) = vs0; *(bf16x8*)(V_lds + (bb) * SHM_V + vst1) = vs1; const int kc = sc * 2;               \
-    *(bf16x8*)(K_lds + (bb) * SHM_K + KSWZ(sr, kc)) = ks0; *(bf16x8*)(K_lds + (bb) * SHM_K + KSWZ(32 + sr, kc)) = ks1;                       \
-    *(bf16x8*)(K_lds + (bb) * SHM_K + KSWZ(rr, 256 + rc * 2)) = kr0; } while (0)
-#define SWAIT() asm volatile("s_waitcnt vmcnt(0)" ::: "memory")
+  const int kbase = ((r32 >> 4) * 384 + (r32 & 15)) * 16 + hi * 256;
+  int kofs[3], vofs[2]; bool krope[3];
+#pragma unroll
+  for (int i = 0; i < 3; ++i) { const int p = 3 * wid + i, row = (p / 6) * 16 + (lane & 15), chunk = 4 * (p % 6) + (lane >> 4);
+    krope[i] = chunk >= 16; kofs[i] = krope[i] ? row * 128 + (chunk - 16) * 16 : row * 4096 + chunk * 16; }
+#pragma unroll
+  for (int i = 0; i < 2; ++i) { const int B = (2 * wid + i) * 1024 + lane * 16, sub = B >> 9, within = (B & 511) >> 1, kk = (sub >> 2) * 8 + (within >> 5);
+    const int k = (kk & ~0xC) | ((kk & 4) << 1) | ((kk & 8) >> 1), c = (sub & 3) * 32 + (within & 31); vofs[i] = k * 4096 + c * 2; }
+#define KROW(j, b_) ((j) < 4 ? ML + (b_) * CTXL + (j) * KVBLK : (b_) * SEQ + ((j) - 4) * KVBLK)
+#define DMA_TILE(j, b_, h_, slot) do { const int rb_ = KROW(j, b_); \
+    const char* kn_ = (const char*)KN + (size_t)rb_ * 4096 + (h_) * 256; const char* kr_ = (const char*)KR + (size_t)rb_ * 128; const char* v_ = (const char*)V + (size_t)rb_ * 4096 + (h_) * 256; \
+    _Pragma("unroll") for (int i_ = 0; i_ < 3; ++i_) __builtin_amdgcn_global_load_lds((const unsigned*)((krope[i_] ? kr_ : kn_) + kofs[i_]), (LAS unsigned*)(ldsl + (slot) * SLOT_K + (3 * wid + i_) * 1024), 16, 0, 0); \
+    _Pragma("unroll") for (int i_ = 0; i_ < 2; ++i_) __builtin_amdgcn_global_load_lds((const unsigned*)(v_ + vofs[i_]), (LAS unsigned*)(ldsl + 3 * SLOT_K + (slot) * SLOT_V + (2 * wid + i_) * 1024), 16, 0, 0); } while (0)
+#define TILE_SYNC() do { asm volatile("s_waitcnt vmcnt(0)" ::: "memory"); __syncthreads(); } while (0)
 #define RESC(a) do { if (__any((a) < 1.f)) { if (hi == 0) al_l[r32] = (a); asm volatile("s_waitcnt lgkmcnt(0)" ::: "memory"); \
     _Pragma("unroll") for (int d = 0; d < 4; ++d) _Pragma("unroll") for (int r = 0; r < 16; ++r) o[d][r] *= al_l[crow(r, hi)]; } } while (0)
-  f32x16 pA0, pA1, pB0, pB1; float mnA, mnB, alA, alB; bf16x8 pa0, pa1, pa2, pa3;
-  SLOAD(0); SWAIT(); SWRITE(0); __syncthreads();
-  qkt(pA0, pA1, K_lds, qr, Qr, r32, hi); partialSM(pA0, pA1, m_reg, mnA, alA);
-  SLOAD(1);
-  SWAIT(); SWRITE(1); __syncthreads();
-  for (int j = 1; j + 1 < NT; j += 2) {
-    SBAR(); qkt(pB0, pB1, K_lds + SHM_K, qr, Qr, r32, hi);
-    finishSM(pA0, pA1, alA, l_reg, pa0, pa1, pa2, pa3); SBAR();
-    SLOAD(j + 1); SBAR();
-    pv_d0(o, vb0, pa0, pa1, pa2, pa3); partialSM(pB0, pB1, m_reg, mnB, alB);
-    __syncthreads(); SWAIT(); SWRITE(0);
-    RESC(alB); __syncthreads();
-    SBAR(); qkt(pA0, pA1, K_lds, qr, Qr, r32, hi);
-    finishSM(pB0, pB1, alB, l_reg, pa0, pa1, pa2, pa3); SBAR();
-    SLOAD(j + 2); SBAR();
-    pv_d0(o, vb0 + SHM_V, pa0, pa1, pa2, pa3); partialSM(pA0, pA1, m_reg, mnA, alA);
-    __syncthreads(); SWAIT(); SWRITE(1);
-    RESC(alA); __syncthreads();
+  const int half = wid >> 2;
+  const int nun_wg = vcu < NUNITS ? (NUNITS - 1 - vcu) / G + 1 : 0, T = nun_wg * NT;
+#define ABAR() do { asm volatile("s_waitcnt lgkmcnt(0)" ::: "memory"); __builtin_amdgcn_s_barrier(); asm volatile("" ::: "memory"); } while (0)
+#define VWAIT() asm volatile("s_waitcnt vmcnt(0)" ::: "memory")
+#define DMA_T(t_) do { const int ui_ = (t_) / NT, j_ = (t_) - ui_ * NT, un_ = vcu + ui_ * G; DMA_TILE(j_, (un_ >> 7), ((un_ >> 3) & 15), ((t_) % 3)); } while (0)
+#define LOADQ(un_) do { const int qb_ = (un_) & 7, h_ = ((un_) >> 3) & 15, b_ = (un_) >> 7; const bf16_t* Qw = Q + (size_t)(b_ * SEQ + qb_ * 256 + wid * QBLK + r32) * 3072 + h_ * 192 + hi * 8; \
+    _Pragma("unroll") for (int d0 = 0; d0 < NQREG; ++d0) qr[d0] = *reinterpret_cast<const bf16x8*>(Qw + d0 * 16); \
+    _Pragma("unroll") for (int d0 = NQREG; d0 < 12; ++d0) *reinterpret_cast<bf16x8*>(Qr + (d0 - NQREG) * 8192) = *reinterpret_cast<const bf16x8*>(Qw + d0 * 16); } while (0)
+#define EPILOGUE(un_) do { const int qb_ = (un_) & 7, h_ = ((un_) >> 3) & 15, b_ = (un_) >> 7; \
+    if (hi == 0) li_l[r32] = l_reg; asm volatile("s_waitcnt lgkmcnt(0)" ::: "memory"); \
+    const size_t ob = (size_t)(b_ * SEQ + qb_ * 256 + wid * QBLK + (lane >> 3)) * DM + h_ * 128 + (lane & 7) * 8; \
+    _Pragma("unroll") for (int hf = 0; hf < 2; ++hf) { \
+      _Pragma("unroll") for (int r = 0; r < 16; ++r) { const float rl = __builtin_amdgcn_rcpf(li_l[crow(r, hi)]); \
+        _Pragma("unroll") for (int dd = 0; dd < 2; ++dd) epi[crow(r, hi) * 64 + dd * 32 + r32] = (bf16_t)(cvt_pk_bf16(o[hf * 2 + dd][r] * rl, 0.f) & 0xffffu); } \
+      asm volatile("s_waitcnt lgkmcnt(0)" ::: "memory"); \
+      _Pragma("unroll") for (int i4 = 0; i4 < 4; ++i4) { const u32x4 ov = *(const u32x4*)(epi + (i4 * 8 + (lane >> 3)) * 64 + (lane & 7) * 8); \
+        const size_t gi = ob + (size_t)(i4 * 8) * DM + hf * 64; const u32x4 gv = *(const u32x4*)(SG + gi); u32x4 zv; \
+        zv.x = cvt_pk_bf16(bf_lo(ov.x) * bf_lo(gv.x), bf_hi(ov.x) * bf_hi(gv.x)); zv.y = cvt_pk_bf16(bf_lo(ov.y) * bf_lo(gv.y), bf_hi(ov.y) * bf_hi(gv.y)); \
+        zv.z = cvt_pk_bf16(bf_lo(ov.z) * bf_lo(gv.z), bf_hi(ov.z) * bf_hi(gv.z)); zv.w = cvt_pk_bf16(bf_lo(ov.w) * bf_lo(gv.w), bf_hi(ov.w) * bf_hi(gv.w)); \
+        *(u32x4*)(Z + gi) = zv; } \
+      asm volatile("s_waitcnt lgkmcnt(0)" ::: "memory"); } } while (0)
+  bf16_t* epi = (bf16_t*)(lds + RING_BYTES + NW * 64 * 4 + SHM_QR + wid * 4096);
+  if (T > 0) {
+    float m_reg = -1e30f, l_reg = 0, mn, al; f32x16 o[4] = {}; bf16x8 qr[NQREG]; f32x16 p0, p1; bf16x8 pa0, pa1, pa2, pa3;
+    DMA_T(0); DMA_T(1);
+    LOADQ(vcu);
+    VWAIT(); __syncthreads();
+    if (half == 1) ABAR();
+    int slot = 0, pslot = 2, t = 0;
+#define SEG_S() do { if (half == 1 && t + 2 < T) DMA_T(t + 2); \
+      partialSM(p0, p1, m_reg, mn, al); RESC(al); finishSM(p0, p1, al, l_reg, pa0, pa1, pa2, pa3); \
+      if (half == 0) VWAIT(); SBAR(); ABAR(); pslot = slot; slot = slot == 2 ? 0 : slot + 1; ++t; } while (0)
+    for (int ui = 0; ui < nun_wg; ++ui) {
+      SBAR();
+      if (half == 0 && t >= 1 && t + 1 < T) DMA_T(t + 1);
+      if (ui > 0) {
+        pv_d0(o, vb0 + pslot * SLOT_V, pa0, pa1, pa2, pa3);
+        EPILOGUE(vcu + (ui - 1) * G);
+        m_reg = -1e30f; l_reg = 0;
+#pragma unroll
+        for (int d = 0; d < 4; ++d) o[d] = f32x16{};
+        LOADQ(vcu + ui * G);
+      }
+      qkt(p0, p1, K_lds + slot * SLOT_K, qr, Qr, kbase);
+      if (half == 1) VWAIT();
+      SBAR(); ABAR();
+      SEG_S();
+      for (int j = 1; j < NT; ++j) {
+        SBAR();
+        if (half == 0 && t + 1 < T) DMA_T(t + 1);
+        qkt(p0, p1, K_lds + slot * SLOT_K, qr, Qr, kbase); SBAR();
+        pv_d0(o, vb0 + pslot * SLOT_V, pa0, pa1, pa2, pa3);
+        if (half == 1) VWAIT();
+        SBAR(); ABAR();
+        SEG_S();
+      }
+    }
+#undef SEG_S
+    pv_d0(o, vb0 + pslot * SLOT_V, pa0, pa1, pa2, pa3);
+    EPILOGUE(vcu + (nun_wg - 1) * G);
+    if (half == 0) ABAR();
   }
-  SBAR(); qkt(pB0, pB1, K_lds + SHM_K, qr, Qr, r32, hi);
-  finishSM(pA0, pA1, alA, l_reg, pa0, pa1, pa2, pa3); SBAR();
-  pv_d0(o, vb0, pa0, pa1, pa2, pa3); partialSM(pB0, pB1, m_reg, mnB, alB);
-  __syncthreads(); RESC(alB);
-  finishSM(pB0, pB1, alB, l_reg, pa0, pa1, pa2, pa3); SBAR();
-  pv_d0(o, vb0 + SHM_V, pa0, pa1, pa2, pa3);
-  if (hi == 0) li_l[r32] = l_reg; asm volatile("s_waitcnt lgkmcnt(0)" ::: "memory");
-  float rli[16];
-#pragma unroll
-  for (int r = 0; r < 16; ++r) rli[r] = __builtin_amdgcn_rcpf(li_l[crow(r, hi)]);
-  const size_t ob = (size_t)(q0 + wid * QBLK) * DM + h * 128 + r32;
-#pragma unroll
-  for (int r = 0; r < 16; ++r) { const size_t orow = ob + (size_t)crow(r, hi) * DM;
-#pragma unroll
-    for (int d0 = 0; d0 < 4; ++d0) { const float g = __uint_as_float((unsigned)SG[orow + d0 * 32] << 16); const float z = o[d0][r] * rli[r] * g;
-      Z[orow + d0 * 32] = (bf16_t)(cvt_pk_bf16(z, 0.f) & 0xffffu); } }
+  asm volatile("s_waitcnt vmcnt(0)" ::: "memory"); __syncthreads();
+#undef ABAR
+#undef VWAIT
+#undef DMA_T
+#undef LOADQ
+#undef EPILOGUE
 #undef KROW
-#undef SLOAD
-#undef SWRITE
-#undef SWAIT
+#undef DMA_TILE
+#undef TILE_SYNC
 #undef RESC
 }
 }
@@ -503,9 +549,9 @@
     __syncthreads();
 }
 constexpr int NWAVES = 8;
-constexpr int LDS_BYTES = 147456;
+constexpr int LDS_BYTES = 163840;
 constexpr int N_PHASES = 12;
-constexpr int MISC_OFF = 135168;
+constexpr int MISC_OFF = 163840 - 256; static_assert(att::SHM_ATTN <= MISC_OFF, "LDS map");
 
 struct Args { const float* in[19]; float* out; unsigned char* ws; int ph_lo, ph_hi; };
 
@@ -518,8 +564,12 @@
 __device__ __forceinline__ void tr_item(const float* W, int K, int N, bf16_t* WT, const float* gk, LAS float* scr, int item, int lane, bool mla_reorder = false) {
     const int nblk = N / 32, kb = item / nblk, nb = item % nblk, k0 = 64 * kb, n0 = 32 * nb;
     const int d0 = mla_reorder ? (nb < 32 ? n0 : (nb < 34 ? n0 + 2048 : n0 - 64)) : n0;
-#pragma unroll 8
-    for (int i = 0; i < 32; ++i) { const int kk = 2 * i + (lane >> 5); float v = W[(size_t)(k0 + kk) * N + n0 + (lane & 31)]; if (gk) v *= gk[k0 + kk]; scr[kk * 33 + (lane & 31)] = v; }
+    f32x4 wv[8];
+#pragma unroll
+    for (int i = 0; i < 8; ++i) wv[i] = *(const f32x4*)(W + (size_t)(k0 + 8 * i + (lane >> 3)) * N + n0 + (lane & 7) * 4);
+#pragma unroll
+    for (int i = 0; i < 8; ++i) { const int kk = 8 * i + (lane >> 3); f32x4 v = wv[i]; if (gk) v = v * gk[k0 + kk];
+        LAS float* d = scr + kk * 33 + (lane & 7) * 4; d[0] = v[0]; d[1] = v[1]; d[2] = v[2]; d[3] = v[3]; }
     asm volatile("s_waitcnt lgkmcnt(0)" ::: "memory");
     const int c = lane & 7;
 #pragma unroll
@@ -539,7 +589,7 @@
     f32x4 acc[9];
 #pragma unroll
     for (int r = 0; r < 9; ++r) acc[r] = (f32x4){0.f, 0.f, 0.f, 0.f};
-#pragma unroll 8
+#pragma unroll 16
     for (int kk = 0; kk < 64; ++kk) { const f32x4 w = *(const f32x4*)(W + (size_t)kk * 6144);
 #pragma unroll
         for (int r = 0; r < 9; ++r) { const float sk = __uint_as_float(__builtin_amdgcn_readlane(__float_as_uint(s[r]), kk)); acc[r] += w * sk; } }
@@ -569,6 +619,29 @@
         const f32x4 hh = v[j] * rstd * g * (sc + 1.f) + sh;
         u32x2 w; w.x = cvt_pk_bf16(hh[0], hh[1]); w.y = cvt_pk_bf16(hh[2], hh[3]);
         *(u32x2*)(orow + col) = w; }
+}
+
+
+template <int WIN> __device__ __forceinline__ void pool_chunk(const bf16_t* Ub, bf16_t* Pb, int t0, int L) {
+    constexpr int LEFT = WIN / 2, RIGHT = WIN - 1 - LEFT, NR = 8 + WIN - 1;
+    u32x4 rw[NR];
+#pragma unroll
+    for (int k = 0; k < NR; ++k) { const int t = t0 - LEFT + k; rw[k] = (t >= 0 && t < L) ? *(const u32x4*)(Ub + (size_t)t * DM) : (u32x4){0u, 0u, 0u, 0u}; }
+    float S8[8];
+#pragma unroll
+    for (int e = 0; e < 8; ++e) S8[e] = 0.f;
+#define ACC8(q_, sgn) do { const u32x4 a_ = (q_); S8[0] += sgn bf_lo(a_.x); S8[1] += sgn bf_hi(a_.x); S8[2] += sgn bf_lo(a_.y); S8[3] += sgn bf_hi(a_.y); \
+                          S8[4] += sgn bf_lo(a_.z); S8[5] += sgn bf_hi(a_.z); S8[6] += sgn bf_lo(a_.w); S8[7] += sgn bf_hi(a_.w); } while (0)
+#pragma unroll
+    for (int k = 0; k < WIN; ++k) ACC8(rw[k], +);
+#pragma unroll
+    for (int i = 0; i < 8; ++i) { const int t = t0 + i; const int lo_ = t - LEFT < 0 ? 0 : t - LEFT, hi_ = t + RIGHT + 1 > L ? L : t + RIGHT + 1;
+        const float inv = 1.f / (float)(hi_ - lo_); const u32x4 w = rw[i + LEFT];
+        u32x4 o; o.x = cvt_pk_bf16(S8[0] * inv - bf_lo(w.x), S8[1] * inv - bf_hi(w.x)); o.y = cvt_pk_bf16(S8[2] * inv - bf_lo(w.y), S8[3] * inv - bf_hi(w.y));
+        o.z = cvt_pk_bf16(S8[4] * inv - bf_lo(w.z), S8[5] * inv - bf_hi(w.z)); o.w = cvt_pk_bf16(S8[6] * inv - bf_lo(w.w), S8[7] * inv - bf_hi(w.w));
+        *(u32x4*)(Pb + (size_t)t * DM) = o;
+        if (i < 7) { ACC8(rw[i + WIN], +); ACC8(rw[i], -); } }
+#undef ACC8
 }
 
 __global__ void __launch_bounds__(NWAVES * 64, 2) mk_fwd(Args args) {
@@ -584,6 +657,10 @@
 #define PHASE_MASK 0xFFF
 #endif
 #define IN(k) (((PHASE_MASK >> (k)) & 1) && lo <= (k) && (k) < hi)
+#ifndef DBL_MASK
+#define DBL_MASK 0
+#endif
+
 #define SEAM(k) do { if (IN(k) && IN((k) + 1)) { if ((k) == 0) grid.sync(); else xcd_barrier(bar); } } while (0)
     volatile LAS unsigned* MISC = (volatile LAS unsigned*)(F.lds + MISC_OFF);
     if (F.tid < 16) MISC[F.tid] = 0u;
@@ -622,11 +699,14 @@
     }
     SEAM(0);
     if (IN(1)) { FRESH();
-        for (int row = F.gw; row < MT; row += F.NGW) {
-            const bool lat = row < ML; const float* src = lat ? x + (size_t)row * DM : ctx + (size_t)(row - ML) * DM; const int r = lat ? row / SEQ : 8;
-            f32x4 v[8]; load_row_f32(src, F.lane, v);
-            const float rstd = __builtin_amdgcn_rsqf(sumsq8(v) * (1.f / DM) + EPS);
-            modulate_store(v, rstd, pre_norm, mod + (size_t)r * 6144, H + (size_t)row * DM, F.lane);
+        for (int row0 = F.gw * 3; row0 < MT; row0 += F.NGW * 3) {
+            f32x4 v[3][8];
+#pragma unroll
+            for (int q = 0; q < 3; ++q) { const int row = row0 + q; const float* src = row < ML ? x + (size_t)row * DM : ctx + (size_t)(row - ML) * DM; load_row_f32(src, F.lane, v[q]); }
+#pragma unroll
+            for (int q = 0; q < 3; ++q) { const int row = row0 + q; const int r = row < ML ? row / SEQ : 8;
+                const float rstd = __builtin_amdgcn_rsqf(sumsq8(v[q]) * (1.f / DM) + EPS);
+                modulate_store(v[q], rstd, pre_norm, mod + (size_t)r * 6144, H + (size_t)row * DM, F.lane); }
         }
     }
     SEAM(1);
@@ -637,29 +717,16 @@
     }
     SEAM(2);
     if (IN(3)) { FRESH();
-        for (int item = gtid; item < (MT / 16) * 256; item += NTHR) {
-            const int cc = item & 255, row0 = (item >> 8) * 16;
+        for (int item = gtid; item < (MT / 8) * 256; item += NTHR) {
+            const int cc = item & 255, row0 = (item >> 8) * 8;
             int base, L; if (row0 < ML) { base = row0 & ~(SEQ - 1); L = SEQ; } else { base = ML + ((row0 - ML) & ~(CTXL - 1)); L = CTXL; }
-            const int t0 = row0 - base, gidx = cc >> 6, win = 2 << gidx, left = win >> 1, right = win - 1 - left;
+            const int t0 = row0 - base, gidx = cc >> 6;
             const bf16_t* Ub = U + (size_t)base * DM + cc * 8; bf16_t* Pb = P + (size_t)base * DM + cc * 8;
-            float S8[8];
-#pragma unroll
-            for (int e = 0; e < 8; ++e) S8[e] = 0.f;
-            const int ta = t0 - left < 0 ? 0 : t0 - left, tb = t0 + right > L - 1 ? L - 1 : t0 + right;
-            for (int t = ta; t <= tb; ++t) { const u32x4 w = *(const u32x4*)(Ub + (size_t)t * DM);
-                S8[0] += bf_lo(w.x); S8[1] += bf_hi(w.x); S8[2] += bf_lo(w.y); S8[3] += bf_hi(w.y); S8[4] += bf_lo(w.z); S8[5] += bf_hi(w.z); S8[6] += bf_lo(w.w); S8[7] += bf_hi(w.w); }
-#pragma unroll 4
-            for (int i = 0; i < 16; ++i) { const int t = t0 + i; const int lo_ = t - left < 0 ? 0 : t - left, hi_ = t + right + 1 > L ? L : t + right + 1;
-                const float inv = 1.f / (float)(hi_ - lo_);
-                const u32x4 w = *(const u32x4*)(Ub + (size_t)t * DM);
-                u32x4 o; o.x = cvt_pk_bf16(S8[0] * inv - bf_lo(w.x), S8[1] * inv - bf_hi(w.x)); o.y = cvt_pk_bf16(S8[2] * inv - bf_lo(w.y), S8[3] * inv - bf_hi(w.y));
-                o.z = cvt_pk_bf16(S8[4] * inv - bf_lo(w.z), S8[5] * inv - bf_hi(w.z)); o.w = cvt_pk_bf16(S8[6] * inv - bf_lo(w.w), S8[7] * inv - bf_hi(w.w));
-                *(u32x4*)(Pb + (size_t)t * DM) = o;
-                const int tn = t + 1 + right, to = t - left;
-                if (tn < L) { const u32x4 a = *(const u32x4*)(Ub + (size_t)tn * DM);
-                    S8[0] += bf_lo(a.x); S8[1] += bf_hi(a.x); S8[2] += bf_lo(a.y); S8[3] += bf_hi(a.y); S8[4] += bf_lo(a.z); S8[5] += bf_hi(a.z); S8[6] += bf_lo(a.w); S8[7] += bf_hi(a.w); }
-                if (to >= 0) { const u32x4 a = *(const u32x4*)(Ub + (size_t)to * DM);
-                    S8[0] -= bf_lo(a.x); S8[1] -= bf_hi(a.x); S8[2] -= bf_lo(a.y); S8[3] -= bf_hi(a.y); S8[4] -= bf_lo(a.z); S8[5] -= bf_hi(a.z); S8[6] -= bf_lo(a.w); S8[7] -= bf_hi(a.w); }
+            switch (gidx) {
+                case 0: pool_chunk<2>(Ub, Pb, t0, L); break;
+                case 1: pool_chunk<4>(Ub, Pb, t0, L); break;
+                case 2: pool_chunk<8>(Ub, Pb, t0, L); break;
+                default: pool_chunk<16>(Ub, Pb, t0, L); break;
             }
         }
     }
@@ -677,20 +744,27 @@
     }
     SEAM(5);
     if (IN(6)) { FRESH();
-        for (int row = F.gw; row < MT; row += F.NGW) {
-            const bool lat = row < ML; const float* src = lat ? x + (size_t)row * DM : ctx + (size_t)(row - ML) * DM; const int r = lat ? row / SEQ : 8;
-            f32x4 v[8], y[8]; load_row_f32(src, F.lane, v);
-            const bf16_t* yr = Y + (size_t)row * DM;
-#pragma unroll
-            for (int j = 0; j < 8; ++j) { const u32x2 w = *(const u32x2*)(yr + 4 * F.lane + 256 * j); y[j] = (f32x4){bf_lo(w.x), bf_hi(w.x), bf_lo(w.y), bf_hi(w.y)}; }
-            const float rsy = __builtin_amdgcn_rsqf(sumsq8(y) * (1.f / DM) + EPS);
-            const float* m0 = mod + (size_t)r * 6144;
-#pragma unroll
-            for (int j = 0; j < 8; ++j) { const int col = 4 * F.lane + 256 * j; const f32x4 gt = *(const f32x4*)(m0 + 2 * DM + col), pn = *(const f32x4*)(post_norm + col);
-                v[j] = v[j] + gt * (y[j] * rsy * pn);
-                if (lat) *(f32x4*)(args.out + (size_t)row * DM + col) = v[j]; }
-            const float rstd = __builtin_amdgcn_rsqf(sumsq8(v) * (1.f / DM) + EPS);
-            modulate_store(v, rstd, pre_norm + DM, mod + (size_t)(9 + r) * 6144, H + (size_t)row * DM, F.lane);
+        for (int row0 = F.gw * 3; row0 < MT; row0 += F.NGW * 3) {
+            f32x4 v[3][8]; u32x2 yw[3][8];
+#pragma unroll
+            for (int q = 0; q < 3; ++q) { const int row = row0 + q; const float* src = row < ML ? x + (size_t)row * DM : ctx + (size_t)(row - ML) * DM; load_row_f32(src, F.lane, v[q]);
+                const bf16_t* yr = Y + (size_t)row * DM;
+#pragma unroll
+                for (int j = 0; j < 8; ++j) yw[q][j] = *(const u32x2*)(yr + 4 * F.lane + 256 * j); }
+#pragma unroll
+            for (int q = 0; q < 3; ++q) { const int row = row0 + q; const bool lat = row < ML; const int r = lat ? row / SEQ : 8;
+                float sy = 0.f;
+#pragma unroll
+                for (int j = 0; j < 8; ++j) { const float a = bf_lo(yw[q][j].x), b = bf_hi(yw[q][j].x), c2 = bf_lo(yw[q][j].y), d = bf_hi(yw[q][j].y); sy += (a * a + b * b) + (c2 * c2 + d * d); }
+                const float rsy = __builtin_amdgcn_rsqf(wave_sum(sy) * (1.f / DM) + EPS);
+                const float* m0 = mod + (size_t)r * 6144;
+#pragma unroll
+                for (int j = 0; j < 8; ++j) { const int col = 4 * F.lane + 256 * j; const f32x4 gt = *(const f32x4*)(m0 + 2 * DM + col), pn = *(const f32x4*)(post_norm + col);
+                    const f32x4 y4 = (f32x4){bf_lo(yw[q][j].x), bf_hi(yw[q][j].x), bf_lo(yw[q][j].y), bf_hi(yw[q][j].y)};
+                    v[q][j] = v[q][j] + gt * (y4 * rsy * pn);
+                    if (lat) *(f32x4*)(args.out + (size_t)row * DM + col) = v[q][j]; }
+                const float rstd = __builtin_amdgcn_rsqf(sumsq8(v[q]) * (1.f / DM) + EPS);
+                modulate_store(v[q], rstd, pre_norm + DM, mod + (size_t)(9 + r) * 6144, H + (size_t)row * DM, F.lane); }
         }
     }
     SEAM(6);
@@ -711,10 +785,7 @@
     SEAM(8);
     if (IN(9)) {
         const int bx = blockIdx.x, vcu = (F.G % 8 == 0) ? (bx % 8) * (F.G / 8) + bx / 8 : bx;
-        for (int un = vcu; un < NB * 16 * (SEQ / 256); un += F.G) {
-            const int qb = un & 7, h = (un >> 3) & 15, b = un >> 7;
-            att::attn_unit(Q, KN, KR, V, SG, Z, b, h, b * SEQ + qb * 256, (char*)lds);
-        }
+        att::attn_phase(Q, KN, KR, V, SG, Z, vcu, F.G, (char*)lds, F.lds);
     }
     SEAM(9);
     if (IN(10)) {
@@ -724,17 +795,25 @@
     }
     SEAM(10);
     if (IN(11)) { FRESH();
-        for (int row = F.gw; row < ML; row += F.NGW) {
-            const int r = row / SEQ;
-            f32x4 v[8], y[8]; load_row_f32(args.out + (size_t)row * DM, F.lane, v);
-            const bf16_t* yr = Y + (size_t)row * DM;
-#pragma unroll
-            for (int j = 0; j < 8; ++j) { const u32x2 w = *(const u32x2*)(yr + 4 * F.lane + 256 * j); y[j] = (f32x4){bf_lo(w.x), bf_hi(w.x), bf_lo(w.y), bf_hi(w.y)}; }
-            const float rsy = __builtin_amdgcn_rsqf(sumsq8(y) * (1.f / DM) + EPS);
-            const float* m1 = mod + (size_t)(9 + r) * 6144;
-#pragma unroll
-            for (int j = 0; j < 8; ++j) { const int col = 4 * F.lane + 256 * j; const f32x4 gt = *(const f32x4*)(m1 + 2 * DM + col), pn = *(const f32x4*)(post_norm + DM + col);
-                *(f32x4*)(args.out + (size_t)row * DM + col) = v[j] + gt * (y[j] * rsy * pn); }
+        for (int row0 = F.gw * 2; row0 < ML; row0 += F.NGW * 2) {
+            f32x4 v[2][8]; u32x2 yw[2][8];
+#pragma unroll
+            for (int q = 0; q < 2; ++q) { const int row = row0 + q; load_row_f32(args.out + (size_t)row * DM, F.lane, v[q]);
+                const bf16_t* yr = Y + (size_t)row * DM;
+#pragma unroll
+                for (int j = 0; j < 8; ++j) yw[q][j] = *(const u32x2*)(yr + 4 * F.lane + 256 * j); }
+#pragma unroll
+            for (int q = 0; q < 2; ++q) { const int row = row0 + q; const int r = row / SEQ;
+                float sy = 0.f;
+#pragma unroll
+                for (int j = 0; j < 8; ++j) { const float a = bf_lo(yw[q][j].x), b = bf_hi(yw[q][j].x), c2 = bf_lo(yw[q][j].y), d = bf_hi(yw[q][j].y); sy += (a * a + b * b) + (c2 * c2 + d * d); }
+                const float rsy = __builtin_amdgcn_rsqf(wave_sum(sy) * (1.f / DM) + EPS);
+                const float* m1 = mod + (size_t)(9 + r) * 6144;
+#pragma unroll
+                for (int j = 0; j < 8; ++j) { const int col = 4 * F.lane + 256 * j; const f32x4 gt = *(const f32x4*)(m1 + 2 * DM + col), pn = *(const f32x4*)(post_norm + DM + col);
+                    const f32x4 y4 = (f32x4){bf_lo(yw[q][j].x), bf_hi(yw[q][j].x), bf_lo(yw[q][j].y), bf_hi(yw[q][j].y)};
+                    *(f32x4*)(args.out + (size_t)row * DM + col) = v[q][j] + gt * (y4 * rsy * pn); }
+            }
         }
     }
 #undef IN
@@ -765,6 +844,6 @@
     hipError_t e = hipLaunchCooperativeKernel((const void*)mk_fwd, dim3(grid), dim3(NWAVES * 64), kargs, LDS_BYTES, stream);
     if (e != hipSuccess) fprintf(stderr, "cooperative launch failed: %s (grid %d)\n", hipGetErrorString(e), grid);
 #else
-    for (int p = 0; p < N_PHASES; ++p) { a.ph_lo = p; a.ph_hi = p + 1; hipLaunchKernelGGL(mk_fwd, dim3(grid), dim3(NWAVES * 64), LDS_BYTES, stream, a); }
+    for (int p = 0; p < N_PHASES; ++p) for (int rep = 0; rep < (((DBL_MASK >> p) & 1) ? 2 : 1); ++rep) { a.ph_lo = p; a.ph_hi = p + 1; hipLaunchKernelGGL(mk_fwd, dim3(grid), dim3(NWAVES * 64), LDS_BYTES, stream, a); }
 #endif
 }
```

After: 1.797 ms. 7.2% less time.
